# Kernel optimization log

Hardware: AMD Instinct MI355X
Metric: run time of the kernel (lower is better)

Reference implementation:

```python
"""One inference step of a 1-layer hybrid streaming encoder (chunk-causal, CHUNK=64).

Layer: x -> RMSNorm -> ONE combined input projection whose columns are partitioned into
  [MLA q-latent (Q_LORA) | MLA kv-latent (KV_LORA) | MLA decoupled rotary key (ROPE_DIM) | Conformer-conv GLU input (2*CONV_CH)]
  head group A: multi-head latent attention (8 heads, compressed KV latent + shared rotary key),
                block-causal chunk mask
  head group B: Conformer convolution module (GLU -> causal depthwise conv width 31 -> LayerNorm over
                channels -> swish); its final pointwise projection is the shared output projection
  per-group output RMSNorm, concat [MLA 512 | conv 512] -> ONE output projection -> residual add
  -> RMSNorm -> SwiGLU FFN -> residual add; final RMSNorm.

Inputs:
  x_prompt        (BATCH, SEQ, D_MODEL)            first chunks, positions 0..SEQ-1
  x_sample        (DEC_BATCH, DEC_SEQ, D_MODEL)    next frames, positions PAST_LEN..PAST_LEN+DEC_SEQ-1
  cache_kv_latent (DEPTH, DEC_BATCH, PAST_LEN, KV_LORA)  normalised compressed KV latent rows
  cache_k_rope    (DEPTH, DEC_BATCH, PAST_LEN, ROPE_DIM) rotated decoupled rotary key rows
  state_conv      (DEPTH, DEC_BATCH, CONV_W-1, CONV_CH)  last 30 GLU-output rows (depthwise conv input)
  then the weights.
Returns the tuple
  (y_prompt      (BATCH, SEQ, D_MODEL),
   y_sample      (DEC_BATCH, DEC_SEQ, D_MODEL),
   new_kv_prompt (DEPTH, BATCH, SEQ, KV_LORA),
   new_kr_prompt (DEPTH, BATCH, SEQ, ROPE_DIM),
   new_cv_prompt (DEPTH, BATCH, CONV_W-1, CONV_CH),
   new_kv_sample (DEPTH, DEC_BATCH, DEC_SEQ, KV_LORA),
   new_kr_sample (DEPTH, DEC_BATCH, DEC_SEQ, ROPE_DIM),
   new_cv_sample (DEPTH, DEC_BATCH, CONV_W-1, CONV_CH))
"""
import math
import jax, jax.numpy as jnp
from jax import lax

D_MODEL = 1024
BATCH = 8
SEQ = 2048
DEPTH = 1
DEC_BATCH = 16
DEC_SEQ = 16
PAST_LEN = 4096

CHUNK = 64
Q_BLOCK = 128
MIX_WIDTH = D_MODEL
MLA_HEADS = 8
NOPE_DIM = 64
ROPE_DIM = 32
V_DIM = 64
MLA_WIDTH = MLA_HEADS * V_DIM
Q_LORA = 384
KV_LORA = 256
ROPE_THETA = 10000.0
ATTN_SCALE = 1.0 / math.sqrt(NOPE_DIM + ROPE_DIM)
CONV_CH = MIX_WIDTH - MLA_WIDTH
CONV_W = 31
CONV_STATE = CONV_W - 1
D_FF = -(-8 * D_MODEL // (3 * 256)) * 256
IN_WIDTH = Q_LORA + KV_LORA + ROPE_DIM + 2 * CONV_CH
EPS = 1e-6


def rms_norm(x, g):
    xf = x.astype(jnp.float32)
    y = xf * lax.rsqrt(jnp.mean(xf * xf, axis=-1, keepdims=True) + EPS)
    return y.astype(x.dtype) * g


def layer_norm(x, g, b):
    xf = x.astype(jnp.float32)
    mu = jnp.mean(xf, axis=-1, keepdims=True)
    xc = xf - mu
    y = xc * lax.rsqrt(jnp.mean(xc * xc, axis=-1, keepdims=True) + EPS)
    return y.astype(x.dtype) * g + b


def rope_angles(pos):
    inv = 1.0 / (ROPE_THETA ** (jnp.arange(0, ROPE_DIM, 2, dtype=jnp.float32) / ROPE_DIM))
    ang = pos.astype(jnp.float32)[:, None] * inv[None, :]
    return jnp.cos(ang), jnp.sin(ang)


def apply_rope(x, cos, sin):
    xf = x.astype(jnp.float32)
    x1, x2 = xf[..., : ROPE_DIM // 2], xf[..., ROPE_DIM // 2:]
    return jnp.concatenate([x1 * cos - x2 * sin, x2 * cos + x1 * sin], axis=-1).astype(x.dtype)


def latent_attend(q_lat, q_pe, c_kv, k_pe, mask):
    s = (jnp.einsum('bqhc,bkc->bhqk', q_lat, c_kv)
         + jnp.einsum('bqhr,bkr->bhqk', q_pe, k_pe)).astype(jnp.float32) * ATTN_SCALE
    if mask is not None:
        s = jnp.where(mask, s, -1e30)
    p = jax.nn.softmax(s, axis=-1).astype(c_kv.dtype)
    return jnp.einsum('bhqk,bkc->bqhc', p, c_kv)


def token_mixers(hn, pos, ckv_past, kpe_past, conv_past,
                 w_in, g_q, w_uq, g_kv, w_uk, w_uv, w_dw, b_dw, g_cn, b_cn, g_om, g_oc, w_out):
    B, S, _ = hn.shape
    proj = hn @ w_in
    cq, ckv, kpe, conv_in = jnp.split(
        proj, [Q_LORA, Q_LORA + KV_LORA, Q_LORA + KV_LORA + ROPE_DIM], axis=-1)
    cos, sin = rope_angles(pos)
    q = (rms_norm(cq, g_q) @ w_uq).reshape(B, S, MLA_HEADS, NOPE_DIM + ROPE_DIM)
    q_nope, q_pe = q[..., :NOPE_DIM], q[..., NOPE_DIM:]
    q_pe = apply_rope(q_pe, cos[:, None, :], sin[:, None, :])
    q_lat = jnp.einsum('bshd,chd->bshc', q_nope, w_uk)
    ckv = rms_norm(ckv, g_kv)
    kpe = apply_rope(kpe, cos, sin)
    a, gate = jnp.split(conv_in, 2, axis=-1)
    u = a * jax.nn.sigmoid(gate)
    if ckv_past is None:
        nb = S // Q_BLOCK
        k_chunk = jnp.arange(S) // CHUNK

        def block(args):
            qi, ql, qp = args
            q_chunk = (qi * Q_BLOCK + jnp.arange(Q_BLOCK)) // CHUNK
            mask = k_chunk[None, :] <= q_chunk[:, None]
            return latent_attend(ql, qp, ckv, kpe, mask)

        qlb = q_lat.reshape(B, nb, Q_BLOCK, MLA_HEADS, KV_LORA).swapaxes(0, 1)
        qpb = q_pe.reshape(B, nb, Q_BLOCK, MLA_HEADS, ROPE_DIM).swapaxes(0, 1)
        o_lat = lax.map(block, (jnp.arange(nb), qlb, qpb))
        o_lat = o_lat.swapaxes(0, 1).reshape(B, S, MLA_HEADS, KV_LORA)
        conv_full = jnp.pad(u, ((0, 0), (CONV_STATE, 0), (0, 0)))
    else:
        keys_c = jnp.concatenate([ckv_past, ckv], axis=1)
        keys_r = jnp.concatenate([kpe_past, kpe], axis=1)
        o_lat = latent_attend(q_lat, q_pe, keys_c, keys_r, None)
        conv_full = jnp.concatenate([conv_past, u], axis=1)
    o_mla = jnp.einsum('bshc,chd->bshd', o_lat, w_uv).reshape(B, S, MLA_WIDTH)
    dw = lax.conv_general_dilated(conv_full, w_dw[:, None, :], (1,), 'VALID',
                                  dimension_numbers=('NWC', 'WIO', 'NWC'),
                                  feature_group_count=CONV_CH) + b_dw
    conv_out = jax.nn.silu(layer_norm(dw, g_cn, b_cn))
    mixed = jnp.concatenate([rms_norm(o_mla, g_om), rms_norm(conv_out, g_oc)], axis=-1) @ w_out
    new_conv = conv_full[:, -CONV_STATE:]
    return mixed, ckv, kpe, new_conv


def encoder_layer(x, pos, ckv_past, kpe_past, conv_past, ln_mix, ln_ffn, w_gate, w_up, w_down, mix_params):
    mixed, ckv, kpe, new_conv = token_mixers(rms_norm(x, ln_mix), pos, ckv_past, kpe_past, conv_past, *mix_params)
    h = x + mixed
    f = rms_norm(h, ln_ffn)
    h = h + (jax.nn.silu(f @ w_gate) * (f @ w_up)) @ w_down
    return h, ckv, kpe, new_conv


def setup_inputs(seed: int = 0) -> dict:
    key = jax.random.key(seed)
    ks = jax.random.split(key, 32)
    n = lambda k, shape, s: jax.random.normal(k, shape, jnp.float32) * s
    gain = lambda k, shape: 1.0 + 0.05 * jax.random.normal(k, shape, jnp.float32)
    return {
        "x_prompt": n(ks[0], (BATCH, SEQ, D_MODEL), 1.0),
        "x_sample": n(ks[1], (DEC_BATCH, DEC_SEQ, D_MODEL), 1.0),
        "cache_kv_latent": n(ks[2], (DEPTH, DEC_BATCH, PAST_LEN, KV_LORA), 1.0),
        "cache_k_rope": n(ks[3], (DEPTH, DEC_BATCH, PAST_LEN, ROPE_DIM), 1.0),
        "state_conv": n(ks[4], (DEPTH, DEC_BATCH, CONV_STATE, CONV_CH), 0.5),
        "ln_mix": gain(ks[5], (DEPTH, D_MODEL)),
        "w_in": n(ks[6], (DEPTH, D_MODEL, IN_WIDTH), D_MODEL ** -0.5),
        "g_q": gain(ks[7], (DEPTH, Q_LORA)),
        "w_uq": n(ks[8], (DEPTH, Q_LORA, MLA_HEADS * (NOPE_DIM + ROPE_DIM)), Q_LORA ** -0.5),
        "g_kv": gain(ks[9], (DEPTH, KV_LORA)),
        "w_uk": n(ks[10], (DEPTH, KV_LORA, MLA_HEADS, NOPE_DIM), KV_LORA ** -0.5),
        "w_uv": n(ks[11], (DEPTH, KV_LORA, MLA_HEADS, V_DIM), KV_LORA ** -0.5),
        "w_dw": n(ks[12], (DEPTH, CONV_W, CONV_CH), CONV_W ** -0.5),
        "b_dw": n(ks[13], (DEPTH, CONV_CH), 0.02),
        "g_cn": gain(ks[14], (DEPTH, CONV_CH)),
        "b_cn": n(ks[15], (DEPTH, CONV_CH), 0.02),
        "g_om": gain(ks[16], (DEPTH, MLA_WIDTH)),
        "g_oc": gain(ks[17], (DEPTH, CONV_CH)),
        "w_out": n(ks[18], (DEPTH, MIX_WIDTH, D_MODEL), MIX_WIDTH ** -0.5),
        "ln_ffn": gain(ks[19], (DEPTH, D_MODEL)),
        "w_gate": n(ks[20], (DEPTH, D_MODEL, D_FF), D_MODEL ** -0.5),
        "w_up": n(ks[21], (DEPTH, D_MODEL, D_FF), D_MODEL ** -0.5),
        "w_down": n(ks[22], (DEPTH, D_FF, D_MODEL), D_FF ** -0.5),
        "g_final": gain(ks[23], (D_MODEL,)),
    }


def reference(x_prompt, x_sample, cache_kv_latent, cache_k_rope, state_conv,
              ln_mix, w_in, g_q, w_uq, g_kv, w_uk, w_uv, w_dw, b_dw, g_cn, b_cn, g_om, g_oc,
              w_out, ln_ffn, w_gate, w_up, w_down, g_final):
    past_len = cache_kv_latent.shape[2]
    pos_p = jnp.arange(x_prompt.shape[1])
    pos_s = past_len + jnp.arange(x_sample.shape[1])
    hp, hs = x_prompt, x_sample
    kv_p, kr_p, cv_p, kv_s, kr_s, cv_s = [], [], [], [], [], []
    for l in range(DEPTH):
        mix_params = (w_in[l], g_q[l], w_uq[l], g_kv[l], w_uk[l], w_uv[l], w_dw[l], b_dw[l],
                      g_cn[l], b_cn[l], g_om[l], g_oc[l], w_out[l])
        hp, a, b, c = encoder_layer(hp, pos_p, None, None, None, ln_mix[l], ln_ffn[l],
                                    w_gate[l], w_up[l], w_down[l], mix_params)
        kv_p.append(a); kr_p.append(b); cv_p.append(c)
        hs, a, b, c = encoder_layer(hs, pos_s, cache_kv_latent[l], cache_k_rope[l], state_conv[l],
                                    ln_mix[l], ln_ffn[l], w_gate[l], w_up[l], w_down[l], mix_params)
        kv_s.append(a); kr_s.append(b); cv_s.append(c)
    y_prompt = rms_norm(hp, g_final)
    y_sample = rms_norm(hs, g_final)
    return (y_prompt, y_sample,
            jnp.stack(kv_p), jnp.stack(kr_p), jnp.stack(cv_p),
            jnp.stack(kv_s), jnp.stack(kr_s), jnp.stack(cv_s))
```

## Files before the change

kernel.hip:

```cpp
#include <hip/hip_runtime.h>
#include <hip/hip_bf16.h>
#include <cstdio>
#include <cstdint>
#include <cmath>
#define LAS __attribute__((address_space(3)))
#define GAS __attribute__((address_space(1)))

constexpr int DM = 1024, NBATCH = 8, SEQ = 2048, SBATCH = 16, SSEQ = 16, PAST = 4096;
constexpr int TP = NBATCH * SEQ, TS = SBATCH * SSEQ, T = TP + TS;
constexpr int QL = 384, KVL = 256, RD = 32, CC = 512, INW = 1696, NH = 8, DFF = 2816, CW = 31, CST = 30;
constexpr int N1 = 1792, NQ = 768, NKV = 1024, NGU = 2 * DFF;
constexpr float EPS = 1e-6f;
constexpr float QSCALE = 0.10206207261596575f * 1.4426950408889634f;
constexpr int NPOS = SEQ + SSEQ;
constexpr size_t O_Y = 0, O_KVP = (size_t)T * DM, O_KRP = O_KVP + (size_t)TP * KVL, O_CVP = O_KRP + (size_t)TP * RD,
                 O_KVS = O_CVP + (size_t)NBATCH * CST * CC, O_KRS = O_KVS + (size_t)TS * KVL, O_CVS = O_KRS + (size_t)TS * RD, O_END = O_CVS + (size_t)SBATCH * CST * CC;
__device__ __forceinline__ int posidx(int row) { return row < TP ? (row & (SEQ - 1)) : SEQ + ((row - TP) & (SSEQ - 1)); }

namespace pg8 {
#define PG8_LAS __attribute__((address_space(3)))
typedef unsigned short bf16_t;
typedef short bf16x8 __attribute__((ext_vector_type(8)));
typedef float f32x4 __attribute__((ext_vector_type(4)));
typedef unsigned u32x4 __attribute__((ext_vector_type(4)));
constexpr int BM = 256, BK = 64, HALF = 128, HTB = HALF * BK * 2  , STAGE_BYTES = 8 * HTB, NXCD = 8, WGM = 8;

__host__ __device__ __forceinline__ int lds_byte(int r, int c) { const int st = (r >> 4) * 2 + (c >> 5), rr = r & 15, cc = c & 31, ob = rr * 64 + cc * 2; return st * 1024 + (ob ^ (((ob >> 9) & 1) << 5)); }
__host__ __device__ __forceinline__ void stage_rc(int b, int& R, int& C) { const int st = b / 1024, sb = b % 1024, swz = sb ^ (((sb >> 9) & 1) << 5); R = (st >> 1) * 16 + swz / 64; C = (st & 1) * 32 + (swz % 64) / 2; }
__host__ __device__ __forceinline__ int perm32(int rho) { const int n = rho >> 4, i = rho & 15; return 8 * (i >> 2) + 4 * n + (i & 3); }

struct Unit { int pm, pn; };
struct Gemm { const bf16_t* A; const bf16_t* Bt; int M, N, K; };

struct StaticOrder {
    int nM, nN, nwg, G, c;
    __host__ __device__ void init(int M, int N, int G_, int c_) { nM = M / BM; nN = N / BM; nwg = nM * nN; G = G_; c = c_; }
    __host__ __device__ bool next(int i, Unit& u) const {
        const long L = (long)i * G + c; if (L >= nwg) return false;
        int wgid = (int)L; { const int q = nwg / NXCD, r = nwg % NXCD, xcd = wgid % NXCD, off = wgid / NXCD; wgid = (xcd < r ? xcd * (q + 1) : r * (q + 1) + (xcd - r) * q) + off; }
        const int nig = WGM * nN, gid = wgid / nig, fm = gid * WGM, gsz = (nM - fm) < WGM ? (nM - fm) : WGM;
        u.pm = fm + ((wgid % nig) % gsz); u.pn = (wgid % nig) / gsz; return true;
    }
    __device__ __forceinline__ void a_ready(const Unit&) const {}
    __device__ __forceinline__ void done(const Unit&) const {}
};


__device__ __forceinline__ unsigned cvt_pk_bf16(float lo, float hi) { unsigned r; asm volatile("v_cvt_pk_bf16_f32 %0, %1, %2" : "=v"(r) : "v"(lo), "v"(hi)); return r; }
__device__ __forceinline__ u32x4 pack8(f32x4 a, f32x4 b) { u32x4 w; w.x = cvt_pk_bf16(a[0], a[1]); w.y = cvt_pk_bf16(a[2], a[3]); w.z = cvt_pk_bf16(b[0], b[1]); w.w = cvt_pk_bf16(b[2], b[3]); return w; }
__device__ __forceinline__ float sq4(f32x4 v) { return (v[0] * v[0] + v[1] * v[1]) + (v[2] * v[2] + v[3] * v[3]); }
__device__ __forceinline__ float sigm(float x) { return __builtin_amdgcn_rcpf(1.f + __builtin_amdgcn_exp2f(-1.4426950408889634f * x)); }
__device__ __forceinline__ f32x4 sigm4(f32x4 x) { return (f32x4){sigm(x[0]), sigm(x[1]), sigm(x[2]), sigm(x[3])}; }
__device__ __forceinline__ void rope4(const float* tab, f32x4& x1, f32x4& x2) {
    const f32x4 t0 = *(const f32x4*)tab, t1 = *(const f32x4*)(tab + 4);
    const f32x4 c = {t0[0], t0[2], t1[0], t1[2]}, s = {t0[1], t0[3], t1[1], t1[3]};
    const f32x4 y1 = x1 * c - x2 * s, y2 = x2 * c + x1 * s; x1 = y1; x2 = y2;
}

struct EpiBf16 {
    static constexpr bool PERM = true, AFTER_DRAIN = false;
    bf16_t* O; int ldc; int split_cols; size_t split_stride;
    __device__ __forceinline__ void operator()(const f32x4 (&acc)[2][2][4][2], const Unit& u, int wr, int wc, int fr, int fq) const {
        const int row0 = u.pm * BM + wr * 64 + fr; int colt = u.pn * BM; bf16_t* base = O;
        if (split_cols) { const int t = colt / split_cols; base += (size_t)t * split_stride; colt -= t * split_cols; }
        const int col0 = colt + wc * 32 + 8 * fq;
#pragma unroll
        for (int ai = 0; ai < 2; ++ai)
#pragma unroll
            for (int m = 0; m < 4; ++m) { bf16_t* rowp = base + (size_t)(row0 + ai * HALF + m * 16) * ldc + col0;
#pragma unroll
                for (int bj = 0; bj < 2; ++bj) *(u32x4*)(rowp + bj * HALF) = pack8(acc[ai][bj][m][0], acc[ai][bj][m][1]); }
    }
};

struct EpiProj {
    static constexpr bool PERM = true, AFTER_DRAIN = false;
    bf16_t *CKVN, *CQ, *KPE, *U; float* out; float* ssq_q; const float* g_kv; const float* rope; PG8_LAS float* ex;
    __device__ __forceinline__ void operator()(const f32x4 (&acc)[2][2][4][2], const Unit& u, int wr, int wc, int fr, int fq) const {
        const bool smp = (u.pm == TP / BM);
        const int rl0 = wr * 64 + fr;
        if (u.pn == 0) {
#pragma unroll
            for (int ai = 0; ai < 2; ++ai)
#pragma unroll
                for (int m = 0; m < 4; ++m) { float s = 0.f;
#pragma unroll
                    for (int bj = 0; bj < 2; ++bj) s += sq4(acc[ai][bj][m][0]) + sq4(acc[ai][bj][m][1]);
                    s += __shfl_xor(s, 16); s += __shfl_xor(s, 32);
                    if (fq == 0) ex[(ai * HALF + rl0 + m * 16) * 4 + wc] = s; }
            asm volatile("s_waitcnt lgkmcnt(0)" ::: "memory"); __builtin_amdgcn_s_barrier(); asm volatile("" ::: "memory");
            const int c0 = wc * 32 + 8 * fq;
            f32x4 g[2][2];
#pragma unroll
            for (int bj = 0; bj < 2; ++bj)
#pragma unroll
                for (int n = 0; n < 2; ++n) g[bj][n] = *(const f32x4*)(g_kv + c0 + bj * HALF + 4 * n);
            float* okv = smp ? out + O_KVS : out + O_KVP + (size_t)u.pm * BM * KVL;
#pragma unroll
            for (int ai = 0; ai < 2; ++ai)
#pragma unroll
                for (int m = 0; m < 4; ++m) { const int rl = ai * HALF + rl0 + m * 16; const f32x4 e = *(const PG8_LAS f32x4*)(ex + rl * 4);
                    const float r = rsqrtf(((e[0] + e[1]) + (e[2] + e[3])) * (1.0f / KVL) + EPS);
                    float* of = okv + (size_t)rl * KVL + c0; bf16_t* ob = CKVN + ((size_t)u.pm * BM + rl) * KVL + c0;
#pragma unroll
                    for (int bj = 0; bj < 2; ++bj) { const f32x4 v0 = acc[ai][bj][m][0] * r * g[bj][0], v1 = acc[ai][bj][m][1] * r * g[bj][1];
                        *(f32x4*)(of + bj * HALF) = v0; *(f32x4*)(of + bj * HALF + 4) = v1; *(u32x4*)(ob + bj * HALF) = pack8(v0, v1); } }
        } else if (u.pn <= 2) {
            const int nbj = (u.pn == 1) ? 2 : 1;
            const int cq0 = (u.pn - 1) * BM + wc * 32 + 8 * fq;
#pragma unroll
            for (int ai = 0; ai < 2; ++ai)
#pragma unroll
                for (int m = 0; m < 4; ++m) { const size_t row = (size_t)u.pm * BM + ai * HALF + rl0 + m * 16; float s = 0.f;
#pragma unroll
                    for (int bj = 0; bj < 2; ++bj) if (bj < nbj) { const f32x4 v0 = acc[ai][bj][m][0], v1 = acc[ai][bj][m][1]; s += sq4(v0) + sq4(v1);
                        *(u32x4*)(CQ + row * QL + cq0 + bj * HALF) = pack8(v0, v1); }
                    s += __shfl_xor(s, 16); s += __shfl_xor(s, 32);
                    if (fq == 0) atomicAdd(ssq_q + row, s);
                    if (u.pn == 2 && wc == 0) { f32x4 x1 = acc[ai][1][m][0], x2 = acc[ai][1][m][1];
                        rope4(rope + ((size_t)posidx((int)row) * 16 + 4 * fq) * 2, x1, x2);
                        float* okr = smp ? out + O_KRS + (row - TP) * RD : out + O_KRP + row * RD;
                        *(f32x4*)(okr + 4 * fq) = x1; *(f32x4*)(okr + 16 + 4 * fq) = x2; *(u32x4*)(KPE + row * RD + 8 * fq) = pack8(x1, x2); } }
        } else {
            const int cu = (u.pn - 3) * HALF + wc * 32 + 8 * fq;
            const bool cvp = !smp && ((u.pm & 7) == 7);
#pragma unroll
            for (int ai = 0; ai < 2; ++ai)
#pragma unroll
                for (int m = 0; m < 4; ++m) { const int rl = ai * HALF + rl0 + m * 16; const size_t row = (size_t)u.pm * BM + rl;
                    const f32x4 u0 = acc[ai][0][m][0] * sigm4(acc[ai][1][m][0]), u1 = acc[ai][0][m][1] * sigm4(acc[ai][1][m][1]);
                    *(u32x4*)(U + row * CC + cu) = pack8(u0, u1);
                    if (smp) { const int r = rl, b = r >> 4, s = r & 15; float* o = out + O_CVS + ((size_t)b * CST + (CST - SSEQ) + s) * CC + cu; *(f32x4*)o = u0; *(f32x4*)(o + 4) = u1; }
                    else if (cvp && rl >= BM - CST) { float* o = out + O_CVP + ((size_t)(u.pm >> 3) * CST + (rl - (BM - CST))) * CC + cu; *(f32x4*)o = u0; *(f32x4*)(o + 4) = u1; } }
        }
    }
};

struct EpiQ {
    static constexpr bool PERM = true, AFTER_DRAIN = false;
    bf16_t* Q; const float* ssq_q; const float* rope;
    __device__ __forceinline__ void operator()(const f32x4 (&acc)[2][2][4][2], const Unit& u, int wr, int wc, int fr, int fq) const {
#pragma unroll
        for (int ai = 0; ai < 2; ++ai)
#pragma unroll
            for (int m = 0; m < 4; ++m) { const size_t row = (size_t)u.pm * BM + ai * HALF + wr * 64 + m * 16 + fr;
                const float rq = rsqrtf(ssq_q[row] * (1.0f / QL) + EPS) * QSCALE; const float* tab = rope + (size_t)posidx((int)row) * 32;
#pragma unroll
                for (int bj = 0; bj < 2; ++bj) { const int c0 = u.pn * BM + bj * HALF + wc * 32 + 8 * fq; const int gi = (c0 >> 3) % 12;
                    f32x4 v0 = acc[ai][bj][m][0] * rq, v1 = acc[ai][bj][m][1] * rq;
                    const int g = gi >= 8 ? gi - 8 : 0; f32x4 y1 = v0, y2 = v1; rope4(tab + g * 8, y1, y2);
                    if (gi >= 8) { v0 = y1; v1 = y2; }
                    *(u32x4*)(Q + row * NQ + c0) = pack8(v0, v1); }
                asm volatile("" ::: "memory"); }
    }
};

struct EpiWo {
    static constexpr bool PERM = true, AFTER_DRAIN = false;
    const float* xp; const float* xs; float* Y; bf16_t* HB; float* ssq_h;
    __device__ __forceinline__ void operator()(const f32x4 (&acc)[2][2][4][2], const Unit& u, int wr, int wc, int fr, int fq) const {
        const bool smp = (u.pm == TP / BM);
#pragma unroll
        for (int ai = 0; ai < 2; ++ai)
#pragma unroll
            for (int m = 0; m < 4; ++m) { const size_t row = (size_t)u.pm * BM + ai * HALF + wr * 64 + m * 16 + fr;
                const float* xr = smp ? xs + (row - TP) * DM : xp + row * DM; float s = 0.f;
#pragma unroll
                for (int bj = 0; bj < 2; ++bj) { const int c0 = u.pn * BM + bj * HALF + wc * 32 + 8 * fq;
                    const f32x4 h0 = *(const f32x4*)(xr + c0) + acc[ai][bj][m][0], h1 = *(const f32x4*)(xr + c0 + 4) + acc[ai][bj][m][1];
                    *(f32x4*)(Y + row * DM + c0) = h0; *(f32x4*)(Y + row * DM + c0 + 4) = h1; *(u32x4*)(HB + row * DM + c0) = pack8(h0, h1);
                    s += sq4(h0) + sq4(h1); }
                s += __shfl_xor(s, 16); s += __shfl_xor(s, 32);
                if (fq == 0) atomicAdd(ssq_h + row, s);
                asm volatile("" ::: "memory"); }
    }
};

struct EpiGU {
    static constexpr bool PERM = true, AFTER_DRAIN = false;
    bf16_t* ACT; const float* ssq_h;
    __device__ __forceinline__ void operator()(const f32x4 (&acc)[2][2][4][2], const Unit& u, int wr, int wc, int fr, int fq) const {
        const int c0 = u.pn * HALF + wc * 32 + 8 * fq;
#pragma unroll
        for (int ai = 0; ai < 2; ++ai)
#pragma unroll
            for (int m = 0; m < 4; ++m) { const size_t row = (size_t)u.pm * BM + ai * HALF + wr * 64 + m * 16 + fr;
                const float r = rsqrtf(ssq_h[row] * (1.0f / DM) + EPS);
                const f32x4 g0 = acc[ai][0][m][0] * r, g1 = acc[ai][0][m][1] * r, u0 = acc[ai][1][m][0] * r, u1 = acc[ai][1][m][1] * r;
                *(u32x4*)(ACT + row * DFF + c0) = pack8(g0 * sigm4(g0) * u0, g1 * sigm4(g1) * u1);
                asm volatile("" ::: "memory"); }
    }
};

struct EpiDown {
    static constexpr bool PERM = true, AFTER_DRAIN = false;
    float* Y;
    __device__ __forceinline__ void operator()(const f32x4 (&acc)[2][2][4][2], const Unit& u, int wr, int wc, int fr, int fq) const {
#pragma unroll
        for (int ai = 0; ai < 2; ++ai)
#pragma unroll
            for (int m = 0; m < 4; ++m) { const size_t row = (size_t)u.pm * BM + ai * HALF + wr * 64 + m * 16 + fr;
#pragma unroll
                for (int bj = 0; bj < 2; ++bj) { float* p = Y + row * DM + u.pn * BM + bj * HALF + wc * 32 + 8 * fq;
                    const f32x4 y0 = *(const f32x4*)p + acc[ai][bj][m][0], y1 = *(const f32x4*)(p + 4) + acc[ai][bj][m][1];
                    *(f32x4*)p = y0; *(f32x4*)(p + 4) = y1; }
                asm volatile("" ::: "memory"); }
    }
};

template <class Epi, class Sched, bool ALIGN_EPI = false, bool SP2 = false>
__device__ __forceinline__ void gemm_phase(PG8_LAS unsigned char* lds, const Gemm g, const Sched& S, const Epi& E) {
    int tid_ = threadIdx.x; asm volatile("" : "+v"(tid_));
    const int tid = tid_, wid = __builtin_amdgcn_readfirstlane(tid >> 6), lane = tid & 63, wr = wid >> 2, wc = wid & 3, fr = lane & 15, fq = lane >> 4;
    int K_ = g.K; asm volatile("" : "+s"(K_));
    const int K = K_, nt = K / BK;
    unsigned voffA[2], voffB[2];
#pragma unroll
    for (int i = 0; i < 2; ++i) { int R, C; stage_rc(tid * 16 + i * 8192, R, C); const int Rb = Epi::PERM ? ((R & ~31) + perm32(R & 31)) : R;
        voffA[i] = (unsigned)(R * K + C) * 2u; voffB[i] = (unsigned)(Rb * K + C) * 2u; }
    const size_t kstep = (size_t)(BK * 2);
    const size_t hstep = (size_t)HALF * K * 2;
    const size_t tstep = 2 * hstep;
    const unsigned ldsw = (unsigned)wid * 1024u;
    const int aoff = lds_byte(wr * 64 + fr, fq * 8), boff = lds_byte(wc * 32 + fr, fq * 8);
#define PG8_SA(b, h) (((b) * 2 + (h)) * HTB)
#define PG8_SB(b, h) ((4 + (b) * 2 + (h)) * HTB)
#define PG8_STAGE(bufoff, gbase, voff) do { _Pragma("unroll") for (int _i = 0; _i < 2; ++_i) \
        __builtin_amdgcn_global_load_lds((const unsigned*)((const char*)(gbase) + (voff)[_i]), (PG8_LAS unsigned*)(lds + (bufoff) + ldsw + _i * 8192), 16, 0, 0); } while (0)
#define PG8_LDA(dst, b, h) do { _Pragma("unroll") for (int m = 0; m < 4; ++m) _Pragma("unroll") for (int k = 0; k < 2; ++k) dst[m][k] = *(const PG8_LAS bf16x8*)(lds + PG8_SA(b, h) + aoff + m * 2048 + k * 1024); } while (0)
#define PG8_LDB(dst, b, h) do { _Pragma("unroll") for (int n = 0; n < 2; ++n) _Pragma("unroll") for (int k = 0; k < 2; ++k) dst[n][k] = *(const PG8_LAS bf16x8*)(lds + PG8_SB(b, h) + boff + n * 2048 + k * 1024); } while (0)
#define PG8_MMA(ai, bj, At, Bt) do { __builtin_amdgcn_s_setprio(1); _Pragma("unroll") for (int m = 0; m < 4; ++m) _Pragma("unroll") for (int n = 0; n < 2; ++n) _Pragma("unroll") for (int k = 0; k < 2; ++k) \
        acc[ai][bj][m][n] = __builtin_amdgcn_mfma_f32_16x16x32_bf16(Bt[n][k], At[m][k], acc[ai][bj][m][n], 0, 0, 0); __builtin_amdgcn_s_setprio(0); } while (0)
#define PG8_WAIT_V(n) asm volatile("s_waitcnt vmcnt(" #n ")" ::: "memory")
#define PG8_WAIT_L(n) asm volatile("s_waitcnt lgkmcnt(" #n ")" ::: "memory")
#define PG8_BAR __builtin_amdgcn_s_barrier()
#define PG8_SCHED __builtin_amdgcn_sched_barrier(0)
    Unit cur, nxt; int ui = 0;
    if (!S.next(0, cur)) return;
    f32x4 acc[2][2][4][2];
#pragma unroll
    for (int a = 0; a < 2; ++a)
#pragma unroll
        for (int b = 0; b < 2; ++b)
#pragma unroll
            for (int m = 0; m < 4; ++m)
#pragma unroll
                for (int n = 0; n < 2; ++n) acc[a][b][m][n] = (f32x4){0.f, 0.f, 0.f, 0.f};
    bf16x8 At[4][2], B0[2][2], B1[2][2];
    const char* cA = (const char*)g.A + (size_t)cur.pm * tstep; const char* cB = (const char*)g.Bt + (size_t)cur.pn * tstep;
    S.a_ready(cur);
    if constexpr (SP2) {
        PG8_STAGE(PG8_SB(0, 0), cB, voffB); PG8_STAGE(PG8_SB(0, 1), cB + hstep, voffB); PG8_STAGE(PG8_SA(0, 0), cA, voffA); PG8_STAGE(PG8_SA(0, 1), cA + hstep, voffA);
        if (wr == 1) PG8_BAR;
        PG8_WAIT_V(2); PG8_BAR;
        PG8_STAGE(PG8_SB(1, 0), cB + kstep, voffB); PG8_STAGE(PG8_SA(1, 0), cA + kstep, voffA); PG8_STAGE(PG8_SB(1, 1), cB + hstep + kstep, voffB);
        PG8_WAIT_V(6); PG8_BAR;
    } else {
        PG8_STAGE(PG8_SB(0, 0), cB, voffB); PG8_STAGE(PG8_SA(0, 0), cA, voffA); PG8_STAGE(PG8_SB(0, 1), cB + hstep, voffB); PG8_STAGE(PG8_SA(0, 1), cA + hstep, voffA);
        if (wr == 1) PG8_BAR;
        PG8_WAIT_V(4); PG8_BAR;
        PG8_STAGE(PG8_SB(1, 0), cB + kstep, voffB); PG8_STAGE(PG8_SA(1, 0), cA + kstep, voffA); PG8_STAGE(PG8_SB(1, 1), cB + hstep + kstep, voffB);
        PG8_WAIT_V(6); PG8_BAR;
    }
    for (;;) {
        const bool has_next = S.next(ui + 1, nxt);
        const char* nA = has_next ? (const char*)g.A + (size_t)nxt.pm * tstep : cA; const char* nB = has_next ? (const char*)g.Bt + (size_t)nxt.pn * tstep : cB;
        for (int t = 0; t < nt; t += 2) {
            const bool last = (t == nt - 2);
            const char* a1 = cA + (size_t)(t + 1) * kstep;
            const char* a2 = last ? nA : cA + (size_t)(t + 2) * kstep; const char* b2 = last ? nB : cB + (size_t)(t + 2) * kstep;
            const char* a3 = a2 + kstep; const char* b3 = b2 + kstep;
            if (last && has_next) S.a_ready(nxt);
            if constexpr (SP2) {
            PG8_LDB(B0, 0, 0); PG8_LDB(B1, 0, 1); PG8_SCHED; PG8_LDA(At, 0, 0); PG8_STAGE(PG8_SA(1, 1), a1 + hstep, voffA);
            PG8_WAIT_V(8); PG8_WAIT_L(0); PG8_BAR; PG8_MMA(0, 0, At, B0); PG8_MMA(0, 1, At, B1); PG8_BAR; PG8_SCHED;
            PG8_LDA(At, 0, 1); PG8_STAGE(PG8_SB(0, 0), b2, voffB); PG8_STAGE(PG8_SB(0, 1), b2 + hstep, voffB); PG8_STAGE(PG8_SA(0, 0), a2, voffA);
            PG8_WAIT_V(8); PG8_WAIT_L(0); PG8_BAR; PG8_MMA(1, 0, At, B0); PG8_MMA(1, 1, At, B1); PG8_BAR; PG8_SCHED;
            PG8_LDB(B0, 1, 0); PG8_LDB(B1, 1, 1); PG8_SCHED; PG8_LDA(At, 1, 0); PG8_STAGE(PG8_SA(0, 1), a2 + hstep, voffA);
            PG8_WAIT_V(8); PG8_WAIT_L(0); PG8_BAR; PG8_MMA(0, 0, At, B0); PG8_MMA(0, 1, At, B1); PG8_BAR; PG8_SCHED;
            PG8_LDA(At, 1, 1); PG8_STAGE(PG8_SB(1, 0), b3, voffB); PG8_STAGE(PG8_SB(1, 1), b3 + hstep, voffB); PG8_STAGE(PG8_SA(1, 0), a3, voffA);
            PG8_WAIT_V(8); PG8_WAIT_L(0); PG8_BAR; PG8_MMA(1, 0, At, B0); PG8_MMA(1, 1, At, B1); PG8_BAR; PG8_SCHED;
            } else {
            PG8_LDB(B0, 0, 0); PG8_SCHED; PG8_LDA(At, 0, 0); PG8_STAGE(PG8_SA(1, 1), a1 + hstep, voffA);
            PG8_WAIT_L(8); PG8_BAR; PG8_WAIT_L(0); PG8_MMA(0, 0, At, B0); PG8_BAR; PG8_SCHED;
            PG8_LDB(B1, 0, 1); PG8_STAGE(PG8_SB(0, 0), b2, voffB);
            PG8_BAR; PG8_WAIT_L(0); PG8_MMA(0, 1, At, B1); PG8_BAR;
            PG8_LDA(At, 0, 1); PG8_STAGE(PG8_SA(0, 0), a2, voffA);
            PG8_BAR; PG8_WAIT_L(0); PG8_MMA(1, 0, At, B0); PG8_BAR; PG8_SCHED;
            PG8_STAGE(PG8_SB(0, 1), b2 + hstep, voffB);
            PG8_WAIT_V(6); PG8_BAR; PG8_MMA(1, 1, At, B1); PG8_BAR;
            PG8_LDB(B0, 1, 0); PG8_SCHED; PG8_LDA(At, 1, 0); PG8_STAGE(PG8_SA(0, 1), a2 + hstep, voffA);
            PG8_WAIT_L(8); PG8_BAR; PG8_WAIT_L(0); PG8_MMA(0, 0, At, B0); PG8_BAR; PG8_SCHED;
            PG8_LDB(B1, 1, 1); PG8_STAGE(PG8_SB(1, 0), b3, voffB);
            PG8_BAR; PG8_WAIT_L(0); PG8_MMA(0, 1, At, B1); PG8_BAR;
            PG8_LDA(At, 1, 1); PG8_STAGE(PG8_SA(1, 0), a3, voffA);
            PG8_BAR; PG8_WAIT_L(0); PG8_MMA(1, 0, At, B0); PG8_BAR; PG8_SCHED;
            PG8_STAGE(PG8_SB(1, 1), b3 + hstep, voffB);
            PG8_WAIT_V(6); PG8_BAR; PG8_MMA(1, 1, At, B1); PG8_BAR;
            }
        }
        if constexpr (ALIGN_EPI) { if (wr == 0) PG8_BAR; }
        if constexpr (!Epi::AFTER_DRAIN) { int t2 = tid; asm volatile("" : "+v"(t2)); const int fr2 = t2 & 15, fq2 = (t2 >> 4) & 3;
            E(acc, cur, wr, wc, fr2, fq2); S.done(cur); }
        if (!has_next) break;
#pragma unroll
        for (int a = 0; a < 2; ++a)
#pragma unroll
            for (int b = 0; b < 2; ++b)
#pragma unroll
                for (int m = 0; m < 4; ++m)
#pragma unroll
                    for (int n = 0; n < 2; ++n) acc[a][b][m][n] = (f32x4){0.f, 0.f, 0.f, 0.f};
        cur = nxt; cA = nA; cB = nB; ++ui;
        if constexpr (ALIGN_EPI) { if (wr == 1) PG8_BAR; }
    }
    PG8_WAIT_V(0);
    if constexpr (!ALIGN_EPI) { if (wr == 0) PG8_BAR; }
    PG8_BAR;
    if constexpr (Epi::AFTER_DRAIN) { E.fused(acc, cur, wr, wc, fr, fq, lds, wid, lane); S.done(cur); }
#undef PG8_SA
#undef PG8_SB
#undef PG8_STAGE
#undef PG8_LDA
#undef PG8_LDB
#undef PG8_MMA
#undef PG8_WAIT_V
#undef PG8_WAIT_L
#undef PG8_BAR
#undef PG8_SCHED
}
}
namespace att {
using bf16x8 = __attribute__((ext_vector_type(8))) short;
using s16x4 = __attribute__((ext_vector_type(4))) short;
using f32x16 = __attribute__((ext_vector_type(16))) float;
using f32x4 = __attribute__((ext_vector_type(4))) float;
using u32x4 = __attribute__((ext_vector_type(4))) unsigned;
using u32x2 = __attribute__((ext_vector_type(2))) unsigned;
typedef unsigned short bf16;
typedef LAS char* lptr;
typedef short v4i16_t __attribute__((ext_vector_type(4)));
#define SBAR() __builtin_amdgcn_sched_barrier(0)
__device__ __forceinline__ int crow(int r, int hi) { return (r & 3) + 8 * (r >> 2) + 4 * hi; }
__device__ __forceinline__ void glds16(const void* gsrc, unsigned lds_dst) { unsigned keep;
    asm volatile("s_mov_b32 %0, m0\n\ts_mov_b32 m0, %2\n\ts_nop 0\n\tglobal_load_lds_dwordx4 %1, off\n\ts_mov_b32 m0, %0" : "=&s"(keep) : "v"(gsrc), "s"(lds_dst) : "memory"); }
__device__ __forceinline__ float max3f(float a, float b, float c) { float r; asm("v_max3_f32 %0, %1, %2, %3" : "=v"(r) : "v"(a), "v"(b), "v"(c)); return r; }
__device__ __forceinline__ float max2f(float a, float b) { float r; asm("v_max_f32_e32 %0, %1, %2" : "=v"(r) : "v"(a), "v"(b)); return r; }
typedef float f32x2_t __attribute__((ext_vector_type(2))); typedef __bf16 bf16x2_t __attribute__((ext_vector_type(2)));
__device__ __forceinline__ unsigned cvtpk_s(float lo, float hi) { f32x2_t v = {lo, hi}; bf16x2_t b = __builtin_convertvector(v, bf16x2_t); return __builtin_bit_cast(unsigned, b); }
__device__ __forceinline__ unsigned short f2bf(float f) { unsigned u = __builtin_bit_cast(unsigned, f); return (unsigned short)((u + 0x7fffu + ((u >> 16) & 1u)) >> 16); }
__device__ __forceinline__ float wave_sum(float v) {
#pragma unroll
    for (int o = 1; o < 64; o <<= 1) v += __shfl_xor(v, o);
    return v;
}
#define WAIT_ALL_BAR() asm volatile("s_waitcnt vmcnt(0) lgkmcnt(0)\n\ts_barrier" ::: "memory")

constexpr int KSLOT = 12288, VSLOT = 8192;
constexpr int L_K = 0, L_V = 2 * KSLOT, L_WS = L_V + 2 * VSLOT, L_OST = L_WS + 8 * 256, L_END = L_OST + 8 * 4096;

__device__ __forceinline__ void qkt6(f32x16& p0, f32x16& p1, const char* Kslot, const bf16x8* qr, int r32, int hi) {
    const char* kb = Kslot + hi * 1024 + r32 * 16;
    const f32x16 z = f32x16{};
#pragma unroll
    for (int d0 = 0; d0 < 6; ++d0) {
        const bf16x8 b0 = *reinterpret_cast<const bf16x8*>(kb + d0 * 2048);
        const bf16x8 b1 = *reinterpret_cast<const bf16x8*>(kb + d0 * 2048 + 512);
        if (d0 == 0) { p0 = __builtin_amdgcn_mfma_f32_32x32x16_bf16(b0, qr[0], z, 0, 0, 0); p1 = __builtin_amdgcn_mfma_f32_32x32x16_bf16(b1, qr[0], z, 0, 0, 0); }
        else { p0 = __builtin_amdgcn_mfma_f32_32x32x16_bf16(b0, qr[d0], p0, 0, 0, 0); p1 = __builtin_amdgcn_mfma_f32_32x32x16_bf16(b1, qr[d0], p1, 0, 0, 0); } }
}
__device__ __forceinline__ float rowmax(const f32x16& p0, const f32x16& p1) {
    float a = max3f(p0[0], p0[1], p1[0]), b = max3f(p0[2], p0[3], p1[1]); a = max3f(a, p1[2], p1[3]);
#pragma unroll
    for (int r = 4; r < 16; r += 4) { a = max3f(a, p0[r], p0[r + 1]); b = max3f(b, p0[r + 2], p0[r + 3]); a = max3f(a, p1[r], p1[r + 1]); b = max3f(b, p1[r + 2], p1[r + 3]); }
    const float m = max2f(a, b);
    auto rr = __builtin_amdgcn_permlane32_swap(__float_as_uint(m), __float_as_uint(m), false, false);
    return max2f(__uint_as_float(rr[0]), __uint_as_float(rr[1]));
}
__device__ __forceinline__ void pv(f32x16* o, int vb, bf16x8 pa0, bf16x8 pa1, bf16x8 pa2, bf16x8 pa3) {
#pragma unroll
    for (int d0 = 0; d0 < 2; ++d0) { s16x4 lo[4], hi[4];
#pragma unroll
        for (int ks = 0; ks < 4; ++ks) {
            asm volatile("ds_read_b64_tr_b16 %0,%1 offset:%c2" : "=&v"(lo[ks]) : "v"(vb), "i"(d0 * 4096 + ks * 1024) : "memory");
            asm volatile("ds_read_b64_tr_b16 %0,%1 offset:%c2" : "=&v"(hi[ks]) : "v"(vb), "i"(d0 * 4096 + ks * 1024 + 512) : "memory"); }
        asm volatile("s_waitcnt lgkmcnt(0)" ::: "memory"); SBAR();
#define PK(k) (bf16x8){lo[k][0], lo[k][1], lo[k][2], lo[k][3], hi[k][0], hi[k][1], hi[k][2], hi[k][3]}
        o[d0] = __builtin_amdgcn_mfma_f32_32x32x16_bf16(pa0, PK(0), o[d0], 0, 0, 0);
        o[d0] = __builtin_amdgcn_mfma_f32_32x32x16_bf16(pa1, PK(1), o[d0], 0, 0, 0);
        o[d0] = __builtin_amdgcn_mfma_f32_32x32x16_bf16(pa2, PK(2), o[d0], 0, 0, 0);
        o[d0] = __builtin_amdgcn_mfma_f32_32x32x16_bf16(pa3, PK(3), o[d0], 0, 0, 0);
#undef PK
    }
}

__device__ __forceinline__ void prompt_unit(int b, int h, int qb, const bf16* Q, const bf16* __restrict__ KN, const bf16* __restrict__ KPE, const bf16* __restrict__ V, bf16* O, char* shm) {
    int tid_ = threadIdx.x; asm volatile("" : "+v"(tid_)); const int tid = tid_, lane = tid & 63, r32 = lane & 31, hi = lane >> 5; const int wid = __builtin_amdgcn_readfirstlane(tid >> 6);
    const long rowbase = (long)b * SEQ; const int q0 = qb * 256;
    const bf16* Qw = Q + (rowbase + q0 + wid * 32) * NQ + h * 96;
    const unsigned lds0 = (unsigned)(uintptr_t)shm;
    float* wsf = (float*)(shm + L_WS) + wid * 64;
    const bf16* ksrc = KN + (rowbase + lane) * 512 + h * 64 + wid * 8;
    const bf16* psrc = KPE + (rowbase + lane) * RD + (wid & 3) * 8;
    const bf16* vsrc = V + (rowbase + 16 * (wid & 3) + (lane >> 2)) * 512 + h * 64 + (wid >> 2) * 32 + (lane & 3) * 8;
    const unsigned kdst = lds0 + L_K + wid * 1024, pdst = lds0 + L_K + (8 + (wid & 3)) * 1024, vdst = lds0 + L_V + wid * 1024;
#define DMA_KV(t, sl) do { glds16(ksrc + (long)(t) * 64 * 512, (unsigned)__builtin_amdgcn_readfirstlane(kdst + (sl) * KSLOT)); \
        if (wid < 4) glds16(psrc + (long)(t) * 64 * RD, (unsigned)__builtin_amdgcn_readfirstlane(pdst + (sl) * KSLOT)); \
        glds16(vsrc + (long)(t) * 64 * 512, (unsigned)__builtin_amdgcn_readfirstlane(vdst + (sl) * VSLOT)); } while (0)
    const int vb0 = (int)(lds0 + L_V) + ((lane >> 4) & 1) * 32 + (lane & 3) * 8 + (4 * hi + ((lane & 15) >> 2)) * 64;
    const char* Kbase = shm + L_K;
    const int NT = 4 * qb + 4, nvis = 4 * qb + (wid >> 1) + 1;
    DMA_KV(0, 0);
    bf16x8 qr[6];
#pragma unroll
    for (int d0 = 0; d0 < 6; ++d0) qr[d0] = *reinterpret_cast<const bf16x8*>(&Qw[(long)r32 * NQ + d0 * 16 + hi * 8]);
    float m = -1e30f, l = 0.f; f32x16 o[2]; o[0] = f32x16{}; o[1] = f32x16{};
    WAIT_ALL_BAR();
    for (int t = 0; t < NT; ++t) {
        const int cur = t & 1;
        if (t + 1 < NT) DMA_KV(t + 1, cur ^ 1);
        if (t < nvis) {
            f32x16 p0, p1;
            qkt6(p0, p1, Kbase + cur * KSLOT, qr, r32, hi);
            const float rm = rowmax(p0, p1);
            const float mn = __builtin_fmaxf(m, rm); const float f = __builtin_amdgcn_exp2f(m - mn); m = mn;
            float sacc = 0.f;
#pragma unroll
            for (int r = 0; r < 16; ++r) { p0[r] = __builtin_amdgcn_exp2f(p0[r] - mn); p1[r] = __builtin_amdgcn_exp2f(p1[r] - mn); sacc += p0[r] + p1[r]; }
            l = l * f + sacc;
            if (__any(f != 1.0f)) {
                if (hi == 0) wsf[r32] = f;
                asm volatile("s_waitcnt lgkmcnt(0)" ::: "memory");
#pragma unroll
                for (int r = 0; r < 16; ++r) { const float fr_ = wsf[crow(r, hi)]; o[0][r] *= fr_; o[1][r] *= fr_; }
            }
            u32x4 pw0 = {cvtpk_s(p0[0], p0[1]), cvtpk_s(p0[2], p0[3]), cvtpk_s(p0[4], p0[5]), cvtpk_s(p0[6], p0[7])};
            u32x4 pw1 = {cvtpk_s(p0[8], p0[9]), cvtpk_s(p0[10], p0[11]), cvtpk_s(p0[12], p0[13]), cvtpk_s(p0[14], p0[15])};
            u32x4 pw2 = {cvtpk_s(p1[0], p1[1]), cvtpk_s(p1[2], p1[3]), cvtpk_s(p1[4], p1[5]), cvtpk_s(p1[6], p1[7])};
            u32x4 pw3 = {cvtpk_s(p1[8], p1[9]), cvtpk_s(p1[10], p1[11]), cvtpk_s(p1[12], p1[13]), cvtpk_s(p1[14], p1[15])};
            pv(o, vb0 + cur * VSLOT, __builtin_bit_cast(bf16x8, pw0), __builtin_bit_cast(bf16x8, pw1), __builtin_bit_cast(bf16x8, pw2), __builtin_bit_cast(bf16x8, pw3));
        }
        WAIT_ALL_BAR();
    }
    { auto rr = __builtin_amdgcn_permlane32_swap(__float_as_uint(l), __float_as_uint(l), false, false); l = __uint_as_float(rr[0]) + __uint_as_float(rr[1]); }
    if (hi == 0) wsf[32 + r32] = l;
    asm volatile("s_waitcnt lgkmcnt(0)" ::: "memory");
    float rli[16];
#pragma unroll
    for (int r = 0; r < 16; ++r) rli[r] = __builtin_amdgcn_rcpf(wsf[32 + crow(r, hi)]);
    bf16* Ow = O + (rowbase + q0 + wid * 32) * 512 + h * 64;
    { bf16* stg = (bf16*)(shm + L_OST) + wid * 2048;
#pragma unroll
        for (int r = 0; r < 16; ++r) { const int orow = crow(r, hi);
#pragma unroll
            for (int d0 = 0; d0 < 2; ++d0) stg[orow * 64 + d0 * 32 + r32] = f2bf(o[d0][r] * rli[r]); }
        asm volatile("s_waitcnt lgkmcnt(0)" ::: "memory");
#pragma unroll
        for (int i = 0; i < 4; ++i) { const int row = i * 8 + (lane >> 3), ch = lane & 7; const u32x4 v = *(const u32x4*)(stg + row * 64 + ch * 8); *(u32x4*)(Ow + (long)row * 512 + ch * 8) = v; } }
    asm volatile("s_waitcnt lgkmcnt(0)\n\ts_barrier" ::: "memory");
#undef DMA_KV
}

constexpr int DQS = 592, D_QL = 0, D_KT = 128 * DQS, D_END = D_KT + 64 * DQS;
__device__ __forceinline__ void decode_unit(int b, int sp, const bf16* Q, const bf16* __restrict__ WUKn, const float* __restrict__ cache_kv, const float* __restrict__ cache_kr,
                                            const bf16* __restrict__ CKVN, const bf16* __restrict__ KPE, float* PART, float* ML, lptr shm) {
    int tid_ = threadIdx.x; asm volatile("" : "+v"(tid_)); const int tid = tid_, lane = tid & 63, fr = lane & 15, g = lane >> 4; const int w = __builtin_amdgcn_readfirstlane(tid >> 6);
    const lptr QLp = shm + D_QL, KTp = shm + D_KT;
    const float* kc = cache_kv + ((size_t)b * PAST + (size_t)sp * 256) * KVL; const float* kr = cache_kr + ((size_t)b * PAST + (size_t)sp * 256) * RD;
    f32x4 pre[9];
#define DEC_LOAD(t) do { const float* kc_ = kc + (size_t)(t) * 64 * KVL + tid * 4; _Pragma("unroll") for (int i_ = 0; i_ < 8; ++i_) pre[i_] = *(const f32x4*)(kc_ + i_ * 2048); \
        pre[8] = *(const f32x4*)(kr + (size_t)(t) * 64 * RD + tid * 4); } while (0)
#define DEC_STORE() do { _Pragma("unroll") for (int i_ = 0; i_ < 8; ++i_) { u32x2 w_; w_.x = cvtpk_s(pre[i_][0], pre[i_][1]); w_.y = cvtpk_s(pre[i_][2], pre[i_][3]); \
            *(LAS u32x2*)(KTp + ((tid >> 6) + 8 * i_) * DQS + (tid & 63) * 8) = w_; } \
        { const int a_ = tid & 7; u32x2 w_; w_.x = cvtpk_s(pre[8][0], pre[8][1]); w_.y = cvtpk_s(pre[8][2], pre[8][3]); \
            *(LAS u32x2*)(KTp + (tid >> 3) * DQS + 512 + 16 * (a_ & 3) + 8 * (a_ >> 2)) = w_; } } while (0)
    DEC_LOAD(0);
    __syncthreads();
    const bf16* qrow = Q + ((size_t)TP + b * SSEQ + fr) * NQ + w * 96;
    *(LAS u32x4*)(QLp + (16 * w + fr) * DQS + 512 + 16 * g) = *(const u32x4*)(qrow + 64 + 8 * g);
    { const bf16x8 qf0 = *(const bf16x8*)(qrow + 8 * g), qf1 = *(const bf16x8*)(qrow + 32 + 8 * g);
#pragma unroll 4
        for (int cb = 0; cb < 16; ++cb) { const bf16* wr_ = WUKn + (size_t)(16 * cb + fr) * 512 + w * 64 + 8 * g;
            f32x4 a = {0.f, 0.f, 0.f, 0.f};
            a = __builtin_amdgcn_mfma_f32_16x16x32_bf16(*(const bf16x8*)wr_, qf0, a, 0, 0, 0);
            a = __builtin_amdgcn_mfma_f32_16x16x32_bf16(*(const bf16x8*)(wr_ + 32), qf1, a, 0, 0, 0);
            u32x2 w_; w_.x = cvtpk_s(a[0], a[1]); w_.y = cvtpk_s(a[2], a[3]);
            *(LAS u32x2*)(QLp + (16 * w + fr) * DQS + (16 * cb + 4 * g) * 2) = w_; } }
    DEC_STORE();
    __syncthreads();
    const int NT = 4 + (sp == 15 ? 1 : 0);
    float m = -1e30f, l = 0.f; f32x4 o[16];
#pragma unroll
    for (int cb = 0; cb < 16; ++cb) o[cb] = (f32x4){0.f, 0.f, 0.f, 0.f};
    for (int t = 0; t < NT; ++t) {
        if (t + 1 < 4) DEC_LOAD(t + 1);
        f32x4 s[4];
#pragma unroll
        for (int kb = 0; kb < 4; ++kb) s[kb] = (f32x4){0.f, 0.f, 0.f, 0.f};
#pragma unroll
        for (int ds = 0; ds < 9; ++ds) { const bf16x8 qf = *(const LAS bf16x8*)(QLp + (16 * w + fr) * DQS + (32 * ds + 8 * g) * 2);
#pragma unroll
            for (int kb = 0; kb < 4; ++kb) { const bf16x8 kf = *(const LAS bf16x8*)(KTp + (16 * kb + fr) * DQS + (32 * ds + 8 * g) * 2);
                s[kb] = __builtin_amdgcn_mfma_f32_16x16x32_bf16(kf, qf, s[kb], 0, 0, 0); } }
        if (t == 4) { s[1] = (f32x4){-1e30f, -1e30f, -1e30f, -1e30f}; s[2] = s[1]; s[3] = s[1]; }
        float rm = __builtin_fmaxf(__builtin_fmaxf(s[0][0], s[0][1]), __builtin_fmaxf(s[0][2], s[0][3]));
#pragma unroll
        for (int kb = 1; kb < 4; ++kb) rm = __builtin_fmaxf(rm, __builtin_fmaxf(__builtin_fmaxf(s[kb][0], s[kb][1]), __builtin_fmaxf(s[kb][2], s[kb][3])));
        rm = __builtin_fmaxf(rm, __shfl_xor(rm, 16)); rm = __builtin_fmaxf(rm, __shfl_xor(rm, 32));
        const float mn = __builtin_fmaxf(m, rm), f = __builtin_amdgcn_exp2f(m - mn); m = mn;
        float ls = 0.f;
#pragma unroll
        for (int kb = 0; kb < 4; ++kb)
#pragma unroll
            for (int i = 0; i < 4; ++i) { s[kb][i] = __builtin_amdgcn_exp2f(s[kb][i] - mn); ls += s[kb][i]; }
        l = l * f + ls;
#pragma unroll
        for (int cb = 0; cb < 16; ++cb) o[cb] *= f;
        u32x4 pw[2];
#pragma unroll
        for (int s2 = 0; s2 < 2; ++s2) pw[s2] = (u32x4){cvtpk_s(s[2 * s2][0], s[2 * s2][1]), cvtpk_s(s[2 * s2][2], s[2 * s2][3]), cvtpk_s(s[2 * s2 + 1][0], s[2 * s2 + 1][1]), cvtpk_s(s[2 * s2 + 1][2], s[2 * s2 + 1][3])};
#pragma unroll
        for (int cb = 0; cb < 16; ++cb)
#pragma unroll
            for (int s2 = 0; s2 < 2; ++s2) { const lptr va = KTp + (32 * s2 + 4 * g + (fr >> 2)) * DQS + (16 * cb + 4 * (fr & 3)) * 2;
                const s16x4 lo = __builtin_bit_cast(s16x4, __builtin_amdgcn_ds_read_tr16_b64_v4i16((LAS v4i16_t*)va));
                const s16x4 hh = __builtin_bit_cast(s16x4, __builtin_amdgcn_ds_read_tr16_b64_v4i16((LAS v4i16_t*)(va + 16 * DQS)));
                const bf16x8 vf = {lo[0], lo[1], lo[2], lo[3], hh[0], hh[1], hh[2], hh[3]};
                o[cb] = __builtin_amdgcn_mfma_f32_16x16x32_bf16(vf, __builtin_bit_cast(bf16x8, pw[s2]), o[cb], 0, 0, 0); }
        __syncthreads();
        if (t + 1 < NT) {
            if (t + 1 < 4) { DEC_STORE(); }
            else {
                for (int idx = tid; idx < 16 * 36; idx += 512) { const int key = idx / 36, ch = idx - key * 36; const size_t row = (size_t)TP + b * SSEQ + key;
                    const u32x4 v = (ch < 32) ? *(const u32x4*)(CKVN + row * KVL + ch * 8) : *(const u32x4*)(KPE + row * RD + (ch - 32) * 8);
                    *(LAS u32x4*)(KTp + key * DQS + ch * 16) = v; }
                for (int idx = tid; idx < 48 * 37; idx += 512) { const int key = 16 + idx / 37, ch = idx % 37; *(LAS u32x4*)(KTp + key * DQS + ch * 16) = (u32x4){0u, 0u, 0u, 0u}; }
            }
        }
        __syncthreads();
    }
    l += __shfl_xor(l, 16); l += __shfl_xor(l, 32);
    const size_t prow = ((size_t)(b * 16 + sp) * 128 + 16 * w + fr);
#pragma unroll
    for (int cb = 0; cb < 16; ++cb) *(f32x4*)(PART + prow * 256 + 16 * cb + 4 * g) = o[cb];
    if (g == 0) { ML[prow * 2] = m; ML[prow * 2 + 1] = l; }
#undef DEC_LOAD
#undef DEC_STORE
}

__device__ __forceinline__ void combine_item(int b, int tok, const float* PART, const float* ML, const bf16* __restrict__ Wkv_t, bf16* OMLA, lptr shm) {
    int tid_ = threadIdx.x; asm volatile("" : "+v"(tid_)); const int tid = tid_, lane = tid & 63; const int h = __builtin_amdgcn_readfirstlane(tid >> 6);
    LAS float* OL = (LAS float*)shm;
    float mv[16], lv[16], M = -1e30f;
#pragma unroll
    for (int s = 0; s < 16; ++s) { const size_t pr = ((size_t)(b * 16 + s) * 128 + 16 * h + tok); mv[s] = ML[pr * 2]; lv[s] = ML[pr * 2 + 1]; M = __builtin_fmaxf(M, mv[s]); }
    f32x4 acc = {0.f, 0.f, 0.f, 0.f}; float L = 0.f;
#pragma unroll
    for (int s = 0; s < 16; ++s) { const size_t pr = ((size_t)(b * 16 + s) * 128 + 16 * h + tok); const float wgt = __builtin_amdgcn_exp2f(mv[s] - M);
        L += wgt * lv[s]; acc += *(const f32x4*)(PART + pr * 256 + 4 * lane) * wgt; }
    const float rl = 1.0f / L;
    __syncthreads();
    *(LAS f32x4*)(OL + h * 256 + 4 * lane) = acc * rl;
    __syncthreads();
    const bf16* wrow = Wkv_t + (size_t)(512 + h * 64 + lane) * KVL;
    float sum = 0.f;
#pragma unroll 4
    for (int c8 = 0; c8 < 32; ++c8) { const u32x4 wv = *(const u32x4*)(wrow + c8 * 8); const f32x4 o0 = *(const LAS f32x4*)(OL + h * 256 + c8 * 8), o1 = *(const LAS f32x4*)(OL + h * 256 + c8 * 8 + 4);
        sum += o0[0] * __uint_as_float(wv.x << 16) + o0[1] * __uint_as_float(wv.x & 0xffff0000u) + o0[2] * __uint_as_float(wv.y << 16) + o0[3] * __uint_as_float(wv.y & 0xffff0000u)
             + o1[0] * __uint_as_float(wv.z << 16) + o1[1] * __uint_as_float(wv.z & 0xffff0000u) + o1[2] * __uint_as_float(wv.w << 16) + o1[3] * __uint_as_float(wv.w & 0xffff0000u); }
    OMLA[((size_t)TP + b * SSEQ + tok) * 512 + h * 64 + lane] = f2bf(sum);
}

constexpr int M_UH = 0, M_WDW = 62 * 1024, M_END = M_WDW + 31 * 2048;
template <int NR> __device__ __forceinline__ void mix_rows(lptr UH, const LAS float* WDW, int lrow0, size_t grow0, const float* bdw, const float* gcn, const float* bcn,
                                                           const bf16* __restrict__ OMLA, bf16* MIX, int lane) {
    float acc[NR][8];
#pragma unroll
    for (int r = 0; r < NR; ++r)
#pragma unroll
        for (int e = 0; e < 8; ++e) acc[r][e] = bdw[e];
#pragma unroll 1
    for (int j = 0; j < CW; ++j) {
        const f32x4 w0 = *(const LAS f32x4*)(WDW + j * 512 + 8 * lane), w1 = *(const LAS f32x4*)(WDW + j * 512 + 8 * lane + 4);
#pragma unroll
        for (int r = 0; r < NR; ++r) { const u32x4 uv = *(const LAS u32x4*)(UH + (lrow0 + r + j) * 1024 + 16 * lane);
            acc[r][0] += __uint_as_float(uv.x << 16) * w0[0]; acc[r][1] += __uint_as_float(uv.x & 0xffff0000u) * w0[1];
            acc[r][2] += __uint_as_float(uv.y << 16) * w0[2]; acc[r][3] += __uint_as_float(uv.y & 0xffff0000u) * w0[3];
            acc[r][4] += __uint_as_float(uv.z << 16) * w1[0]; acc[r][5] += __uint_as_float(uv.z & 0xffff0000u) * w1[1];
            acc[r][6] += __uint_as_float(uv.w << 16) * w1[2]; acc[r][7] += __uint_as_float(uv.w & 0xffff0000u) * w1[3]; }
    }
#pragma unroll
    for (int r = 0; r < NR; ++r) {
        float s = 0.f;
#pragma unroll
        for (int e = 0; e < 8; ++e) s += acc[r][e];
        const float mu = wave_sum(s) * (1.0f / CC);
        float q = 0.f;
#pragma unroll
        for (int e = 0; e < 8; ++e) { acc[r][e] -= mu; q += acc[r][e] * acc[r][e]; }
        const float rs = rsqrtf(wave_sum(q) * (1.0f / CC) + EPS);
        float q2 = 0.f;
#pragma unroll
        for (int e = 0; e < 8; ++e) { const float ln = acc[r][e] * rs * gcn[e] + bcn[e]; const float co = ln * __builtin_amdgcn_rcpf(1.f + __builtin_amdgcn_exp2f(-1.4426950408889634f * ln)); acc[r][e] = co; q2 += co * co; }
        const float r2 = rsqrtf(wave_sum(q2) * (1.0f / CC) + EPS);
        const size_t row = grow0 + r;
        u32x4 ov; ov.x = cvtpk_s(acc[r][0] * r2, acc[r][1] * r2); ov.y = cvtpk_s(acc[r][2] * r2, acc[r][3] * r2); ov.z = cvtpk_s(acc[r][4] * r2, acc[r][5] * r2); ov.w = cvtpk_s(acc[r][6] * r2, acc[r][7] * r2);
        *(u32x4*)(MIX + row * DM + 512 + 8 * lane) = ov;
        const u32x4 om = *(const u32x4*)(OMLA + row * 512 + 8 * lane);
        float x[8] = {__uint_as_float(om.x << 16), __uint_as_float(om.x & 0xffff0000u), __uint_as_float(om.y << 16), __uint_as_float(om.y & 0xffff0000u),
                      __uint_as_float(om.z << 16), __uint_as_float(om.z & 0xffff0000u), __uint_as_float(om.w << 16), __uint_as_float(om.w & 0xffff0000u)};
        float q3 = 0.f;
#pragma unroll
        for (int e = 0; e < 8; ++e) q3 += x[e] * x[e];
        const float r3 = rsqrtf(wave_sum(q3) * (1.0f / 512.0f) + EPS);
        u32x4 o2; o2.x = cvtpk_s(x[0] * r3, x[1] * r3); o2.y = cvtpk_s(x[2] * r3, x[3] * r3); o2.z = cvtpk_s(x[4] * r3, x[5] * r3); o2.w = cvtpk_s(x[6] * r3, x[7] * r3);
        *(u32x4*)(MIX + row * DM + 8 * lane) = o2;
    }
}
#undef SBAR
}

constexpr int NWAVES = 8;
#ifndef MK_N_LAUNCHES
#define MK_N_LAUNCHES 1
#endif
constexpr int NPHASE = 10;
constexpr int N_LAUNCHES = MK_N_LAUNCHES;

constexpr size_t MiB = 1u << 20;
constexpr size_t WS_CTL = 0, CTL_ZERO_BYTES = 512 * 1024;
constexpr size_t WS_W1 = 1 * MiB, WS_WQ = 5 * MiB, WS_WKV = 6 * MiB, WS_WO = 7 * MiB, WS_WGU = 9 * MiB, WS_WD = 20 * MiB, WS_WUKN = 25 * MiB + 512 * 1024, WS_ROPE = 26 * MiB;
constexpr size_t WS_XN = 27 * MiB, WS_MIX = WS_XN, WS_CQ = 60 * MiB, WS_CKVN = 73 * MiB, WS_KPE = 82 * MiB, WS_U = 84 * MiB, WS_Q = 101 * MiB, WS_ACT = 27 * MiB;
constexpr size_t WS_KN = 126 * MiB, WS_V = 142 * MiB, WS_OMLA = 158 * MiB, WS_HB = 175 * MiB, WS_PART = 208 * MiB, WS_ML = 240 * MiB, WS_END = 241 * MiB;
static_assert(WS_W1 + (size_t)N1 * DM * 2 <= WS_WQ && WS_WQ + (size_t)NQ * QL * 2 <= WS_WKV && WS_WKV + (size_t)NKV * KVL * 2 <= WS_WO && WS_WO + (size_t)DM * DM * 2 <= WS_WGU &&
              WS_WGU + (size_t)NGU * DM * 2 <= WS_WD && WS_WD + (size_t)DM * DFF * 2 <= WS_WUKN && WS_WUKN + (size_t)KVL * 512 * 2 <= WS_ROPE && WS_ROPE + (size_t)NPOS * 16 * 8 <= WS_XN, "weight map");
static_assert(WS_XN + (size_t)T * DM * 2 <= WS_CQ && WS_CQ + (size_t)T * QL * 2 <= WS_CKVN && WS_CKVN + (size_t)T * KVL * 2 <= WS_KPE && WS_KPE + (size_t)T * RD * 2 <= WS_U &&
              WS_U + (size_t)T * CC * 2 <= WS_Q && WS_Q + (size_t)T * NQ * 2 <= WS_KN && WS_ACT + (size_t)T * DFF * 2 <= WS_KN && WS_KN + (size_t)TP * 512 * 2 <= WS_V &&
              WS_V + (size_t)TP * 512 * 2 <= WS_OMLA && WS_OMLA + (size_t)T * 512 * 2 <= WS_HB && WS_HB + (size_t)T * DM * 2 <= WS_PART && WS_PART + (size_t)256 * 128 * 256 * 4 <= WS_ML &&
              WS_ML + (size_t)256 * 128 * 2 * 4 <= WS_END, "activation map");
constexpr int CW_TMO = 0, CW_CODE = 1, CW_BAR = 4096, CW_SSQ_Q = 16384, CW_SSQ_H = CW_SSQ_Q + T;
static_assert((size_t)(CW_SSQ_H + T) * 4 <= CTL_ZERO_BYTES, "CTL words inside the memset region");
constexpr int RING_OFF = 0, RING_BYTES = 131072, EX_OFF = RING_BYTES, LDSCTL_OFF = EX_OFF + 4096, MISC_OFF = LDSCTL_OFF + 320, LDS_BYTES = 147456;
static_assert(MISC_OFF + 128 <= LDS_BYTES && att::L_END <= RING_BYTES && att::D_END <= RING_BYTES && att::M_END <= RING_BYTES, "LDS map");

typedef unsigned short bf16;
typedef unsigned v4u __attribute__((ext_vector_type(4)));
typedef float f32x4 __attribute__((ext_vector_type(4)));
typedef GAS unsigned gu32;
#define RLX_AGENT __ATOMIC_RELAXED, __HIP_MEMORY_SCOPE_AGENT
#define LDS_WAIT() asm volatile("s_waitcnt lgkmcnt(0)" ::: "memory")
#define VM_WAIT() asm volatile("s_waitcnt vmcnt(0)" ::: "memory")
__device__ __forceinline__ unsigned f2bf(float f) { unsigned u = __builtin_bit_cast(unsigned, f); return (u + 0x7fffu + ((u >> 16) & 1u)) >> 16; }
__device__ __forceinline__ unsigned pk2(float lo, float hi) { return f2bf(lo) | (f2bf(hi) << 16); }

#define XB_TMO      128
#define XB_XCNT(j)  (256  + 64 * (j))
#define XB_XSUB(j)  (1280 + 64 * (j))
#define XB_XGEN(j)  (2304 + 64 * (j))
#define XB_TOP      3328
#define XB_TOPGEN   3392
#define XCD_BAR_WORDS 3456
#define XB_SPIN_CAP (1u << 18)

__device__ __forceinline__ unsigned xb_ld(unsigned* p)              { return __hip_atomic_load(p, __ATOMIC_RELAXED, __HIP_MEMORY_SCOPE_AGENT); }
__device__ __forceinline__ unsigned xb_add(unsigned* p, unsigned v) { return __hip_atomic_fetch_add(p, v, __ATOMIC_RELAXED, __HIP_MEMORY_SCOPE_AGENT); }
__device__ __forceinline__ unsigned xb_xcc_id() { return (unsigned)__builtin_amdgcn_s_getreg((3 << 11) | 20) & 0xFu; }
#define XB_SPIN(cond, bar) do { unsigned _sp = 0; while (cond) { __builtin_amdgcn_s_sleep(1); \
    if ((++_sp & 255u) == 0u) { if (xb_ld(&(bar)[XB_TMO])) break; if (_sp > XB_SPIN_CAP) { atomicAdd(&(bar)[XB_TMO], 1u); break; } } } } while (0)

struct XcdBarrier {
    unsigned* bar; unsigned x;
    volatile LAS unsigned* st;
};

__device__ __forceinline__ XcdBarrier xcd_barrier_post(unsigned* bar, volatile LAS unsigned* st) {
    XcdBarrier b; b.bar = bar; b.x = xb_xcc_id(); b.st = st;
    if (threadIdx.x == 0) (void)xb_add(&bar[XB_XCNT(b.x)], 1u);
    return b;
}
__device__ __forceinline__ void xcd_barrier_complete(unsigned* bar, unsigned x, unsigned& nloc, unsigned& nx) {
    const unsigned G = gridDim.x * gridDim.y * gridDim.z;
    unsigned sum, cnt, mine, sp = 0u;
    for (;;) {
        sum = 0u; cnt = 0u; mine = 0u;
#pragma unroll
        for (unsigned j = 0; j < 16; ++j) { const unsigned c = xb_ld(&bar[XB_XCNT(j)]); sum += c; cnt += (c > 0u) ? 1u : 0u; mine = (j == x) ? c : mine; }
        if (sum == G) break;
        __builtin_amdgcn_s_sleep(1);
        if ((++sp & 255u) == 0u) { if (xb_ld(&bar[XB_TMO])) break; if (sp > XB_SPIN_CAP) { atomicAdd(&bar[XB_TMO], 1u); break; } }
    }
    nloc = mine > 0u ? mine : 1u; nx = cnt > 0u ? cnt : 1u;
}

__device__ __forceinline__ void xcd_barrier(const XcdBarrier& b) {
    asm volatile("s_waitcnt vmcnt(0)" ::: "memory");
    __syncthreads();
    if (threadIdx.x == 0) {
        unsigned* bar = b.bar;
        __builtin_amdgcn_s_waitcnt(0);
        unsigned nloc = b.st[0], nx = b.st[1];
        if (nloc == 0u) { xcd_barrier_complete(bar, b.x, nloc, nx); b.st[0] = nloc; b.st[1] = nx; }
        const unsigned old = xb_add(&bar[XB_XSUB(b.x)], 1u);
        const unsigned gen = old / nloc;
        if (old + 1u == (gen + 1u) * nloc) {
            __builtin_amdgcn_fence(__ATOMIC_RELEASE, "agent");
            asm volatile("s_waitcnt vmcnt(0)" ::: "memory");
            const unsigned og = xb_add(&bar[XB_TOP], 1u);
            const unsigned tg = og / nx;
            if (og + 1u == (tg + 1u) * nx) xb_add(&bar[XB_TOPGEN], 1u);
            else XB_SPIN(xb_ld(&bar[XB_TOPGEN]) == tg, bar);
            __builtin_amdgcn_fence(__ATOMIC_ACQUIRE, "agent");
            xb_add(&bar[XB_XGEN(b.x)], 1u);
            asm volatile("s_waitcnt vmcnt(0)" ::: "memory");
        } else {
            XB_SPIN(xb_ld(&bar[XB_XGEN(b.x)]) == gen, bar);
            __builtin_amdgcn_fence(__ATOMIC_ACQUIRE, "agent");
            asm volatile("s_waitcnt vmcnt(0)" ::: "memory");
        }
    }
    __syncthreads();
}


template <class Src> __device__ __forceinline__ void p0_transpose_item(const Src& S, int K, bf16* WT, LAS float* scr, int item, int lane) {
    const int nblk = Src::N / 32, kb = item / nblk, nb = item % nblk, k0 = 64 * kb, n0 = 32 * nb;
#pragma unroll 8
    for (int i = 0; i < 32; ++i) { const int kk = 2 * i + (lane >> 5); scr[kk * 33 + (lane & 31)] = S.load(k0 + kk, n0 + (lane & 31)); }
    LDS_WAIT(); asm volatile("" ::: "memory");
    const int c = lane & 7;
#pragma unroll
    for (int j = 0; j < 4; ++j) { const int n = (lane >> 3) + 8 * j; const LAS float* s = scr + (8 * c) * 33 + n;
        v4u o; o.x = pk2(s[0 * 33], s[1 * 33]); o.y = pk2(s[2 * 33], s[3 * 33]); o.z = pk2(s[4 * 33], s[5 * 33]); o.w = pk2(s[6 * 33], s[7 * 33]);
        *(GAS v4u*)(WT + (size_t)(n0 + n) * K + k0 + 8 * c) = o; }
    LDS_WAIT(); asm volatile("" ::: "memory");
}
struct SrcW1 { static constexpr int N = N1; const float* w;
    __device__ __forceinline__ float load(int k, int n) const { int col;
        if (n < 256) col = QL + n;
        else if (n < 640) col = n - 256;
        else if (n < 672) { const int p = n - 640; col = QL + KVL + ((p >> 2) & 1) * 16 + 4 * (p >> 3) + (p & 3); }
        else if (n < 768) return 0.f;
        else { const int q = (n - 768) & 255, t = (n - 768) >> 8; col = QL + KVL + RD + ((q >> 7) ? CC : 0) + 128 * t + (q & 127); }
        return w[(size_t)k * INW + col]; } };
struct SrcWq { static constexpr int N = NQ; const float* w; const float* g;
    __device__ __forceinline__ float load(int k, int n) const { const int h = n / 96, r = n - h * 96; int col = h * 96 + r;
        if (r >= 64) { const int p = r - 64; col = h * 96 + 64 + ((p >> 2) & 1) * 16 + 4 * (p >> 3) + (p & 3); }
        return w[(size_t)k * NQ + col] * g[k]; } };
struct SrcWkv { static constexpr int N = NKV; const float* w;
    __device__ __forceinline__ float load(int k, int n) const { return w[(size_t)k * 512 + (n & 511)]; } };
struct SrcWo { static constexpr int N = DM; const float* w; const float* g;
    __device__ __forceinline__ float load(int k, int n) const { return w[(size_t)k * DM + n] * g[k & 511]; } };
struct SrcWgu { static constexpr int N = NGU; const float* w; const float* ln;
    __device__ __forceinline__ float load(int k, int n) const { const int t = n >> 8, q = n & 255, j = 128 * t + (q & 127); return w[(size_t)k * DFF + j] * ln[k]; } };
struct SrcWd { static constexpr int N = DM; const float* w;
    __device__ __forceinline__ float load(int k, int n) const { return w[(size_t)k * DM + n]; } };

__device__ __forceinline__ void rms_row(const float* xrow, const float* g, bf16* out_bf, float* out_f32, int lane) {
    const GAS f32x4* xr = (const GAS f32x4*)xrow + lane; const GAS f32x4* gr = (const GAS f32x4*)g + lane;
    f32x4 v[4]; float s = 0.f;
#pragma unroll
    for (int j = 0; j < 4; ++j) { v[j] = xr[64 * j]; s += (v[j].x * v[j].x + v[j].y * v[j].y) + (v[j].z * v[j].z + v[j].w * v[j].w); }
    const float r = rsqrtf(att::wave_sum(s) * (1.0f / DM) + EPS);
#pragma unroll
    for (int j = 0; j < 4; ++j) { const f32x4 o = v[j] * r * gr[64 * j];
        if (out_bf) { GAS unsigned long long* o8 = (GAS unsigned long long*)out_bf + lane; o8[64 * j] = (unsigned long long)pk2(o.x, o.y) | ((unsigned long long)pk2(o.z, o.w) << 32); }
        else ((GAS f32x4*)out_f32 + lane)[64 * j] = o; }
}

struct Args { const float* in[24]; float* out; unsigned char* ws; int ph_lo, ph_hi; };
__global__ void __launch_bounds__(NWAVES * 64, 2) mk_fwd(Args args) {
    extern __shared__ __attribute__((aligned(16))) unsigned char lds[];
    LAS unsigned char* const ldsp = (LAS unsigned char*)lds;
    volatile LAS unsigned* const MISC = (volatile LAS unsigned*)(ldsp + MISC_OFF);
    const int tid0 = threadIdx.x, wave = __builtin_amdgcn_readfirstlane(tid0 >> 6);
#define PHASE_IDS() int tid = tid0; asm volatile("" : "+v"(tid)); const int lane = tid & 63; const int gtid = (int)blockIdx.x * (NWAVES * 64) + tid; (void)lane; (void)gtid
    const int G = gridDim.x; const int vcu = (G % 8 == 0) ? ((int)blockIdx.x % 8) * (G / 8) + (int)blockIdx.x / 8 : (int)blockIdx.x;
    unsigned char* const ws = args.ws; float* const out = args.out;
    gu32* const ctl = (gu32*)(ws + WS_CTL);
    const float *x_p = args.in[0], *x_s = args.in[1], *cache_kv = args.in[2], *cache_kr = args.in[3], *st_conv = args.in[4], *ln_mix = args.in[5], *w_in = args.in[6], *g_q = args.in[7],
                *w_uq = args.in[8], *g_kv = args.in[9], *w_uk = args.in[10], *w_uv = args.in[11], *w_dw = args.in[12], *b_dw = args.in[13], *g_cn = args.in[14], *b_cn = args.in[15],
                *g_om = args.in[16], *g_oc = args.in[17], *w_out = args.in[18], *ln_ffn = args.in[19], *w_gate = args.in[20], *w_up = args.in[21], *w_down = args.in[22], *g_final = args.in[23];
    bf16 *W1t = (bf16*)(ws + WS_W1), *Wq_t = (bf16*)(ws + WS_WQ), *Wkv_t = (bf16*)(ws + WS_WKV), *Wo_t = (bf16*)(ws + WS_WO), *Wgu_t = (bf16*)(ws + WS_WGU), *Wd_t = (bf16*)(ws + WS_WD), *WUKn = (bf16*)(ws + WS_WUKN);
    float* ROPE = (float*)(ws + WS_ROPE);
    bf16 *XN = (bf16*)(ws + WS_XN), *MIX = (bf16*)(ws + WS_MIX), *CQ = (bf16*)(ws + WS_CQ), *CKVN = (bf16*)(ws + WS_CKVN), *KPE = (bf16*)(ws + WS_KPE), *U = (bf16*)(ws + WS_U), *Q = (bf16*)(ws + WS_Q),
         *ACT = (bf16*)(ws + WS_ACT), *KN = (bf16*)(ws + WS_KN), *V = (bf16*)(ws + WS_V), *OMLA = (bf16*)(ws + WS_OMLA), *HB = (bf16*)(ws + WS_HB);
    float *PART = (float*)(ws + WS_PART), *ML = (float*)(ws + WS_ML), *SSQ_Q = (float*)(ws + WS_CTL) + CW_SSQ_Q, *SSQ_H = (float*)(ws + WS_CTL) + CW_SSQ_H, *Y = out + O_Y;

    for (int u = tid0; u < (LDS_BYTES - LDSCTL_OFF) / 4; u += NWAVES * 64) ((LAS unsigned*)(ldsp + LDSCTL_OFF))[u] = 0u;
    __syncthreads();
    XcdBarrier bar; bar.bar = (unsigned*)(ctl + CW_BAR); bar.x = 0; bar.st = nullptr;
    if (N_LAUNCHES != NPHASE) bar = xcd_barrier_post((unsigned*)(ctl + CW_BAR), MISC + 8);
#define GRID_BAR() do { if (N_LAUNCHES == NPHASE) { if (tid0 == 0) __hip_atomic_store(ctl + CW_TMO, 0xBADBA0u, RLX_AGENT); } else { xcd_barrier(bar); } } while (0)
    const int lo = args.ph_lo, hi = args.ph_hi;
#define IN(k) (lo <= (k) && (k) < hi)
#define BOTH(k) (IN(k) && IN((k) + 1))
    const int gw = vcu * NWAVES + wave, NGW = G * NWAVES, NGT = G * NWAVES * 64;

    if (IN(0)) {
        PHASE_IDS();
        LAS float* scr = (LAS float*)(ldsp + RING_OFF + wave * 16384);
        constexpr int I_1 = (DM / 64) * (N1 / 32), I_Q = (QL / 64) * (NQ / 32), I_KV = (KVL / 64) * (NKV / 32), I_O = (DM / 64) * (DM / 32), I_GU = (DM / 64) * (NGU / 32), I_D = (DFF / 64) * (DM / 32);
        constexpr int NITEMS = I_1 + I_Q + I_KV + I_O + I_GU + I_D;
        for (int it = gw; it < NITEMS; it += NGW) {
            int r = it;
            if (r < I_1) { p0_transpose_item(SrcW1{w_in}, DM, W1t, scr, r, lane); continue; } r -= I_1;
            if (r < I_Q) { p0_transpose_item(SrcWq{w_uq, g_q}, QL, Wq_t, scr, r, lane); continue; } r -= I_Q;
            if (r < I_KV) { const bool second = (r % (NKV / 32)) * 32 >= 512; p0_transpose_item(SrcWkv{second ? w_uv : w_uk}, KVL, Wkv_t, scr, r, lane); continue; } r -= I_KV;
            if (r < I_O) { const bool second = (r / (DM / 32)) * 64 >= 512; p0_transpose_item(SrcWo{w_out, second ? g_oc : g_om}, DM, Wo_t, scr, r, lane); continue; } r -= I_O;
            if (r < I_GU) { const bool up = (((r % (NGU / 32)) * 32) & 255) >= 128; p0_transpose_item(SrcWgu{up ? w_up : w_gate, ln_ffn}, DM, Wgu_t, scr, r, lane); continue; } r -= I_GU;
            p0_transpose_item(SrcWd{w_down}, DFF, Wd_t, scr, r, lane);
        }
        for (int m = gw; m < T; m += NGW) rms_row(m < TP ? x_p + (size_t)m * DM : x_s + (size_t)(m - TP) * DM, ln_mix, XN + (size_t)m * DM, nullptr, lane);
        for (int i = gtid; i < NPOS * 16; i += NGT) { const int pi = i >> 4, fi = i & 15; const int pos = pi < SEQ ? pi : PAST + (pi - SEQ);
            const double ang = (double)pos * exp2(-(double)fi * 0.8304820237218406);
            ROPE[2 * i] = (float)cos(ang); ROPE[2 * i + 1] = (float)sin(ang); }
        for (int i = gtid; i < KVL * 512 / 4; i += NGT) { const f32x4 v = *(const f32x4*)(w_uk + (size_t)i * 4); *(unsigned long long*)(WUKn + (size_t)i * 4) = (unsigned long long)pk2(v.x, v.y) | ((unsigned long long)pk2(v.z, v.w) << 32); }
        for (int i = gtid; i < SBATCH * (CST - SSEQ) * CC / 4; i += NGT) { const int c4 = i % (CC / 4), r = (i / (CC / 4)) % (CST - SSEQ), b = i / ((CC / 4) * (CST - SSEQ));
            *(f32x4*)(out + O_CVS + ((size_t)b * CST + r) * CC + c4 * 4) = *(const f32x4*)(st_conv + ((size_t)b * CST + SSEQ + r) * CC + c4 * 4); }
        if (BOTH(0)) GRID_BAR();
    }
    if (IN(1)) {
        pg8::Gemm g{XN, W1t, T, N1, DM}; pg8::StaticOrder S; S.init(T, N1, G, (int)blockIdx.x);
        pg8::EpiProj E{CKVN, CQ, KPE, U, out, SSQ_Q, g_kv, ROPE, (LAS float*)(ldsp + EX_OFF)};
        pg8::gemm_phase<pg8::EpiProj, pg8::StaticOrder, true, true>(ldsp + RING_OFF, g, S, E);
        if (BOTH(1)) GRID_BAR();
    }
    if (IN(2)) {
        { pg8::Gemm g{CQ, Wq_t, T, NQ, QL}; pg8::StaticOrder S; S.init(T, NQ, G, (int)blockIdx.x);
          pg8::EpiQ E{Q, SSQ_Q, ROPE};
          pg8::gemm_phase<pg8::EpiQ, pg8::StaticOrder, true, true>(ldsp + RING_OFF, g, S, E); }
        { pg8::Gemm g{CKVN, Wkv_t, TP, NKV, KVL}; pg8::StaticOrder S; S.init(TP, NKV, G, (int)blockIdx.x);
          pg8::EpiBf16 E{KN, 512, 512, (size_t)(WS_V - WS_KN) / 2};
          pg8::gemm_phase<pg8::EpiBf16, pg8::StaticOrder, true, true>(ldsp + RING_OFF, g, S, E); }
        if (BOTH(2)) GRID_BAR();
    }
    if (IN(3)) {
        PHASE_IDS();
        for (int p = vcu; p < 256; p += G) { const int bh = p >> 2, s = p & 3;
            att::prompt_unit(bh >> 3, bh & 7, 7 - s, Q, KN, KPE, V, OMLA, (char*)lds + RING_OFF);
            att::prompt_unit(bh >> 3, bh & 7, s, Q, KN, KPE, V, OMLA, (char*)lds + RING_OFF); }
        for (int p = vcu; p < 256; p += G) att::decode_unit(p >> 4, p & 15, Q, WUKn, cache_kv, cache_kr, CKVN, KPE, PART, ML, (att::lptr)(ldsp + RING_OFF));
        if (BOTH(3)) GRID_BAR();
    }
    if (IN(4)) {
        PHASE_IDS();
        for (int p = vcu; p < 256; p += G) att::combine_item(p >> 4, p & 15, PART, ML, Wkv_t, OMLA, (att::lptr)(ldsp + RING_OFF));
        if (BOTH(4)) GRID_BAR();
    }
    if (IN(5)) {
        PHASE_IDS();
        const att::lptr UH = (att::lptr)(ldsp + RING_OFF + att::M_UH); LAS float* WDW = (LAS float*)(ldsp + RING_OFF + att::M_WDW);
        __syncthreads();
        for (int i = tid; i < CW * CC / 4; i += NWAVES * 64) *(LAS f32x4*)(WDW + 4 * i) = *(const f32x4*)(w_dw + 4 * i);
        float bdw[8], gcn[8], bcn[8];
#pragma unroll
        for (int e = 0; e < 8; ++e) { bdw[e] = b_dw[8 * lane + e]; gcn[e] = g_cn[8 * lane + e]; bcn[e] = b_cn[8 * lane + e]; }
        for (int it = vcu; it < 512 + SBATCH; it += G) {
            __syncthreads();
            if (it < 512) { const int r0 = it * 32, b = r0 >> 11, s0 = r0 & (SEQ - 1);
                for (int i = tid; i < 62 * 64; i += NWAVES * 64) { const int lr = i >> 6, ch = i & 63, s = s0 - CST + lr;
                    v4u v = {0u, 0u, 0u, 0u}; if (s >= 0) v = *(const v4u*)(U + ((size_t)b * SEQ + s) * CC + ch * 8);
                    *(LAS v4u*)(UH + lr * 1024 + ch * 16) = v; }
                __syncthreads();
                att::mix_rows<4>(UH, WDW, wave * 4, (size_t)r0 + wave * 4, bdw, gcn, bcn, OMLA, MIX, lane);
            } else { const int bs = it - 512;
                for (int i = tid; i < 46 * 64; i += NWAVES * 64) { const int lr = i >> 6, ch = i & 63; v4u v;
                    if (lr < CST) { const float* sp = st_conv + ((size_t)bs * CST + lr) * CC + ch * 8; const f32x4 a = *(const f32x4*)sp, c = *(const f32x4*)(sp + 4);
                        v.x = pk2(a.x, a.y); v.y = pk2(a.z, a.w); v.z = pk2(c.x, c.y); v.w = pk2(c.z, c.w); }
                    else v = *(const v4u*)(U + ((size_t)TP + bs * SSEQ + (lr - CST)) * CC + ch * 8);
                    *(LAS v4u*)(UH + lr * 1024 + ch * 16) = v; }
                __syncthreads();
                att::mix_rows<2>(UH, WDW, wave * 2, (size_t)TP + bs * SSEQ + wave * 2, bdw, gcn, bcn, OMLA, MIX, lane);
            }
        }
        if (BOTH(5)) GRID_BAR();
    }
    if (IN(6)) {
        pg8::Gemm g{MIX, Wo_t, T, DM, DM}; pg8::StaticOrder S; S.init(T, DM, G, (int)blockIdx.x);
        pg8::EpiWo E{x_p, x_s, Y, HB, SSQ_H};
        pg8::gemm_phase<pg8::EpiWo, pg8::StaticOrder, true, true>(ldsp + RING_OFF, g, S, E);
        if (BOTH(6)) GRID_BAR();
    }
    if (IN(7)) {
        pg8::Gemm g{HB, Wgu_t, T, NGU, DM}; pg8::StaticOrder S; S.init(T, NGU, G, (int)blockIdx.x);
        pg8::EpiGU E{ACT, SSQ_H};
        pg8::gemm_phase<pg8::EpiGU, pg8::StaticOrder, true, true>(ldsp + RING_OFF, g, S, E);
        if (BOTH(7)) GRID_BAR();
    }
    if (IN(8)) {
        pg8::Gemm g{ACT, Wd_t, T, DM, DFF}; pg8::StaticOrder S; S.init(T, DM, G, (int)blockIdx.x);
        pg8::EpiDown E{Y};
        pg8::gemm_phase<pg8::EpiDown, pg8::StaticOrder, true, true>(ldsp + RING_OFF, g, S, E);
        if (BOTH(8)) GRID_BAR();
    }
    if (IN(9)) {
        PHASE_IDS();
        for (int m = gw; m < T; m += NGW) rms_row(Y + (size_t)m * DM, g_final, nullptr, Y + (size_t)m * DM, lane);
    }
#undef IN
#undef BOTH
}

extern "C" void kernel_launch(void* const* d_in, const int* in_sizes, int n_in, void* d_out, int out_size, void* d_ws, size_t ws_size, hipStream_t stream) {
    static int grid = 0;
    if (grid == 0) {
        if (n_in != 24 || in_sizes[0] != TP * DM || (size_t)out_size != O_END || ws_size < WS_END) { fprintf(stderr, "kernel_launch: shape mismatch (n_in %d, in0 %d, out %d, ws %zu); nothing launched\n", n_in, n_in > 0 ? in_sizes[0] : -1, out_size, ws_size); grid = -1; return; }
        int dev = 0, cus = 0, per_cu = 0;
        if (hipGetDevice(&dev) != hipSuccess || hipDeviceGetAttribute(&cus, hipDeviceAttributeMultiprocessorCount, dev) != hipSuccess) { fprintf(stderr, "kernel_launch: device query failed\n"); grid = -1; return; }
        if (hipFuncSetAttribute((const void*)mk_fwd, hipFuncAttributeMaxDynamicSharedMemorySize, LDS_BYTES) != hipSuccess) { fprintf(stderr, "kernel_launch: hipFuncSetAttribute failed\n"); grid = -1; return; }
        if (hipOccupancyMaxActiveBlocksPerMultiprocessor(&per_cu, (const void*)mk_fwd, NWAVES * 64, LDS_BYTES) != hipSuccess || per_cu < 1) { fprintf(stderr, "kernel_launch: occupancy query says %d workgroups per CU; nothing launched\n", per_cu); (void)hipGetLastError(); grid = -1; return; }
        grid = cus;
    }
    if (grid < 0) return;
    if (hipMemsetAsync((char*)d_ws + WS_CTL, 0, CTL_ZERO_BYTES, stream) != hipSuccess) { fprintf(stderr, "kernel_launch: hipMemsetAsync failed\n"); return; }
    Args a{};
    for (int i = 0; i < 24; ++i) a.in[i] = (const float*)d_in[i];
    a.out = (float*)d_out; a.ws = (unsigned char*)d_ws;
    for (int li = 0; li < N_LAUNCHES; ++li) {
        a.ph_lo = (N_LAUNCHES == NPHASE) ? li : 0; a.ph_hi = (N_LAUNCHES == NPHASE) ? li + 1 : NPHASE;
        hipLaunchKernelGGL(mk_fwd, dim3(grid), dim3(NWAVES * 64), LDS_BYTES, stream, a);
        const hipError_t le = hipPeekAtLastError();
        if (le != hipSuccess) { fprintf(stderr, "kernel_launch: launch %d failed: %s\n", li, hipGetErrorName(le)); break; }
    }
}
```

Baseline: 792.4 us.

## Split-K the sample row panel of Wo and down GEMMs, fuse residual into accumulator init

```diff
diff --git a/kernel.hip b/kernel.hip
--- a/kernel.hip
+++ b/kernel.hip
@@ -29,7 +29,7 @@
 __host__ __device__ __forceinline__ void stage_rc(int b, int& R, int& C) { const int st = b / 1024, sb = b % 1024, swz = sb ^ (((sb >> 9) & 1) << 5); R = (st >> 1) * 16 + swz / 64; C = (st & 1) * 32 + (swz % 64) / 2; }
 __host__ __device__ __forceinline__ int perm32(int rho) { const int n = rho >> 4, i = rho & 15; return 8 * (i >> 2) + 4 * n + (i & 3); }
 
-struct Unit { int pm, pn; };
+struct Unit { int pm, pn, kt0, nt, kind; };
 struct Gemm { const bf16_t* A; const bf16_t* Bt; int M, N, K; };
 
 struct StaticOrder {
@@ -39,7 +39,7 @@
         const long L = (long)i * G + c; if (L >= nwg) return false;
         int wgid = (int)L; { const int q = nwg / NXCD, r = nwg % NXCD, xcd = wgid % NXCD, off = wgid / NXCD; wgid = (xcd < r ? xcd * (q + 1) : r * (q + 1) + (xcd - r) * q) + off; }
         const int nig = WGM * nN, gid = wgid / nig, fm = gid * WGM, gsz = (nM - fm) < WGM ? (nM - fm) : WGM;
-        u.pm = fm + ((wgid % nig) % gsz); u.pn = (wgid % nig) / gsz; return true;
+        u.pm = fm + ((wgid % nig) % gsz); u.pn = (wgid % nig) / gsz; u.kt0 = 0; u.nt = 0; u.kind = 0; return true;
     }
     __device__ __forceinline__ void a_ready(const Unit&) const {}
     __device__ __forceinline__ void done(const Unit&) const {}
@@ -58,7 +58,7 @@
 }
 
 struct EpiBf16 {
-    static constexpr bool PERM = true, AFTER_DRAIN = false;
+    static constexpr bool PERM = true, AFTER_DRAIN = false, HAS_INIT = false;
     bf16_t* O; int ldc; int split_cols; size_t split_stride;
     __device__ __forceinline__ void operator()(const f32x4 (&acc)[2][2][4][2], const Unit& u, int wr, int wc, int fr, int fq) const {
         const int row0 = u.pm * BM + wr * 64 + fr; int colt = u.pn * BM; bf16_t* base = O;
@@ -74,7 +74,7 @@
 };
 
 struct EpiProj {
-    static constexpr bool PERM = true, AFTER_DRAIN = false;
+    static constexpr bool PERM = true, AFTER_DRAIN = false, HAS_INIT = false;
     bf16_t *CKVN, *CQ, *KPE, *U; float* out; float* ssq_q; const float* g_kv; const float* rope; PG8_LAS float* ex;
     __device__ __forceinline__ void operator()(const f32x4 (&acc)[2][2][4][2], const Unit& u, int wr, int wc, int fr, int fq) const {
         const bool smp = (u.pm == TP / BM);
@@ -137,14 +137,19 @@
 };
 
 struct EpiQ {
-    static constexpr bool PERM = true, AFTER_DRAIN = false;
+    static constexpr bool PERM = true, AFTER_DRAIN = false, HAS_INIT = false;
     bf16_t* Q; const float* ssq_q; const float* rope;
     __device__ __forceinline__ void operator()(const f32x4 (&acc)[2][2][4][2], const Unit& u, int wr, int wc, int fr, int fq) const {
+        float rr[2][4];
 #pragma unroll
         for (int ai = 0; ai < 2; ++ai)
 #pragma unroll
+            for (int m = 0; m < 4; ++m) rr[ai][m] = ssq_q[(size_t)u.pm * BM + ai * HALF + wr * 64 + m * 16 + fr];
+#pragma unroll
+        for (int ai = 0; ai < 2; ++ai)
+#pragma unroll
             for (int m = 0; m < 4; ++m) { const size_t row = (size_t)u.pm * BM + ai * HALF + wr * 64 + m * 16 + fr;
-                const float rq = rsqrtf(ssq_q[row] * (1.0f / QL) + EPS) * QSCALE; const float* tab = rope + (size_t)posidx((int)row) * 32;
+                const float rq = rsqrtf(rr[ai][m] * (1.0f / QL) + EPS) * QSCALE; const float* tab = rope + (size_t)posidx((int)row) * 32;
 #pragma unroll
                 for (int bj = 0; bj < 2; ++bj) { const int c0 = u.pn * BM + bj * HALF + wc * 32 + 8 * fq; const int gi = (c0 >> 3) % 12;
                     f32x4 v0 = acc[ai][bj][m][0] * rq, v1 = acc[ai][bj][m][1] * rq;
@@ -155,56 +160,136 @@
     }
 };
 
+struct PanelSplitOrder {
+    StaticOrder so; int nmini, mt;
+    __device__ __forceinline__ void init(int G_, int c_, int K, int mt_, bool minis = true) { so.init(TP, DM, G_, c_); mt = mt_; nmini = minis ? 4 * (K / BK / mt_) : 0; }
+    __device__ __forceinline__ bool next(int i, Unit& u) const {
+        const long L = (long)i * so.G + so.c;
+        if (L < so.nwg) return so.next(i, u);
+        const int m = (int)(L - so.nwg); if (m >= nmini) return false;
+        u.pm = TP / BM; u.pn = m & 3; u.kt0 = (m >> 2) * mt; u.nt = mt; u.kind = 1; return true;
+    }
+    __device__ __forceinline__ void a_ready(const Unit&) const {}
+    __device__ __forceinline__ void done(const Unit&) const {}
+};
+
 struct EpiWo {
-    static constexpr bool PERM = true, AFTER_DRAIN = false;
-    const float* xp; const float* xs; float* Y; bf16_t* HB; float* ssq_h;
+    static constexpr bool PERM = true, AFTER_DRAIN = false, HAS_INIT = true;
+    const float* xp; bf16_t* HB; float* ssq_h; float* SLAB; int mt; int probe;
+    __device__ __forceinline__ void init(f32x4 (&acc)[2][2][4][2], const Unit& u, int wr, int wc, int fr, int fq) const {
+        const int cb = u.pn * BM + wc * 32 + 8 * fq;
+        if (u.kind == 0) {
+#pragma unroll
+            for (int ai = 0; ai < 2; ++ai)
+#pragma unroll
+                for (int m = 0; m < 4; ++m) { const float* xr = xp + ((size_t)u.pm * BM + ai * HALF + wr * 64 + m * 16 + fr) * DM + cb;
+#pragma unroll
+                    for (int bj = 0; bj < 2; ++bj)
+#pragma unroll
+                        for (int n = 0; n < 2; ++n) acc[ai][bj][m][n] = *(const f32x4*)(xr + bj * HALF + 4 * n); }
+        } else {
+#pragma unroll
+            for (int ai = 0; ai < 2; ++ai)
+#pragma unroll
+                for (int m = 0; m < 4; ++m)
+#pragma unroll
+                    for (int bj = 0; bj < 2; ++bj)
+#pragma unroll
+                        for (int n = 0; n < 2; ++n) acc[ai][bj][m][n] = (f32x4){0.f, 0.f, 0.f, 0.f};
+        }
+    }
     __device__ __forceinline__ void operator()(const f32x4 (&acc)[2][2][4][2], const Unit& u, int wr, int wc, int fr, int fq) const {
-        const bool smp = (u.pm == TP / BM);
-#pragma unroll
-        for (int ai = 0; ai < 2; ++ai)
-#pragma unroll
-            for (int m = 0; m < 4; ++m) { const size_t row = (size_t)u.pm * BM + ai * HALF + wr * 64 + m * 16 + fr;
-                const float* xr = smp ? xs + (row - TP) * DM : xp + row * DM; float s = 0.f;
-#pragma unroll
-                for (int bj = 0; bj < 2; ++bj) { const int c0 = u.pn * BM + bj * HALF + wc * 32 + 8 * fq;
-                    const f32x4 h0 = *(const f32x4*)(xr + c0) + acc[ai][bj][m][0], h1 = *(const f32x4*)(xr + c0 + 4) + acc[ai][bj][m][1];
-                    *(f32x4*)(Y + row * DM + c0) = h0; *(f32x4*)(Y + row * DM + c0 + 4) = h1; *(u32x4*)(HB + row * DM + c0) = pack8(h0, h1);
-                    s += sq4(h0) + sq4(h1); }
-                s += __shfl_xor(s, 16); s += __shfl_xor(s, 32);
-                if (fq == 0) atomicAdd(ssq_h + row, s);
-                asm volatile("" ::: "memory"); }
+        const int cb = u.pn * BM + wc * 32 + 8 * fq;
+        if (probe == 2) {
+#pragma unroll
+            for (int ai = 0; ai < 2; ++ai)
+#pragma unroll
+                for (int bj = 0; bj < 2; ++bj)
+#pragma unroll
+                    for (int m = 0; m < 4; ++m) asm volatile("" :: "v"(acc[ai][bj][m][0]), "v"(acc[ai][bj][m][1]));
+            return; }
+        if (u.kind == 0) {
+#pragma unroll
+            for (int ai = 0; ai < 2; ++ai)
+#pragma unroll
+                for (int m = 0; m < 4; ++m) { const size_t row = (size_t)u.pm * BM + ai * HALF + wr * 64 + m * 16 + fr; float s = 0.f;
+#pragma unroll
+                    for (int bj = 0; bj < 2; ++bj) { *(u32x4*)(HB + row * DM + cb + bj * HALF) = pack8(acc[ai][bj][m][0], acc[ai][bj][m][1]); s += sq4(acc[ai][bj][m][0]) + sq4(acc[ai][bj][m][1]); }
+                    s += __shfl_xor(s, 16); s += __shfl_xor(s, 32);
+                    if (fq == 0) atomicAdd(ssq_h + row, s); }
+        } else { const int sl = u.kt0 / mt;
+#pragma unroll
+            for (int ai = 0; ai < 2; ++ai)
+#pragma unroll
+                for (int m = 0; m < 4; ++m) { const int rl = ai * HALF + wr * 64 + m * 16 + fr;
+#pragma unroll
+                    for (int bj = 0; bj < 2; ++bj) { float* sp = SLAB + ((size_t)sl * BM + rl) * DM + cb + bj * HALF; *(f32x4*)sp = acc[ai][bj][m][0]; *(f32x4*)(sp + 4) = acc[ai][bj][m][1]; } }
+        }
     }
 };
 
 struct EpiGU {
-    static constexpr bool PERM = true, AFTER_DRAIN = false;
+    static constexpr bool PERM = true, AFTER_DRAIN = false, HAS_INIT = false;
     bf16_t* ACT; const float* ssq_h;
     __device__ __forceinline__ void operator()(const f32x4 (&acc)[2][2][4][2], const Unit& u, int wr, int wc, int fr, int fq) const {
         const int c0 = u.pn * HALF + wc * 32 + 8 * fq;
+        float rr[2][4];
 #pragma unroll
         for (int ai = 0; ai < 2; ++ai)
 #pragma unroll
+            for (int m = 0; m < 4; ++m) rr[ai][m] = ssq_h[(size_t)u.pm * BM + ai * HALF + wr * 64 + m * 16 + fr];
+#pragma unroll
+        for (int ai = 0; ai < 2; ++ai)
+#pragma unroll
             for (int m = 0; m < 4; ++m) { const size_t row = (size_t)u.pm * BM + ai * HALF + wr * 64 + m * 16 + fr;
-                const float r = rsqrtf(ssq_h[row] * (1.0f / DM) + EPS);
+                const float r = rsqrtf(rr[ai][m] * (1.0f / DM) + EPS);
                 const f32x4 g0 = acc[ai][0][m][0] * r, g1 = acc[ai][0][m][1] * r, u0 = acc[ai][1][m][0] * r, u1 = acc[ai][1][m][1] * r;
-                *(u32x4*)(ACT + row * DFF + c0) = pack8(g0 * sigm4(g0) * u0, g1 * sigm4(g1) * u1);
-                asm volatile("" ::: "memory"); }
+                *(u32x4*)(ACT + row * DFF + c0) = pack8(g0 * sigm4(g0) * u0, g1 * sigm4(g1) * u1); }
     }
 };
 
 struct EpiDown {
-    static constexpr bool PERM = true, AFTER_DRAIN = false;
-    float* Y;
+    static constexpr bool PERM = true, AFTER_DRAIN = false, HAS_INIT = true;
+    bf16_t* H2; const bf16_t* HB; float* SLAB; int mt;
+    __device__ __forceinline__ void init(f32x4 (&acc)[2][2][4][2], const Unit& u, int wr, int wc, int fr, int fq) const {
+        const int cb = u.pn * BM + wc * 32 + 8 * fq;
+        if (u.kind == 0) {
+#pragma unroll
+            for (int ai = 0; ai < 2; ++ai)
+#pragma unroll
+                for (int m = 0; m < 4; ++m) { const bf16_t* p = HB + ((size_t)u.pm * BM + ai * HALF + wr * 64 + m * 16 + fr) * DM + cb;
+#pragma unroll
+                    for (int bj = 0; bj < 2; ++bj) { const u32x4 h = *(const u32x4*)(p + bj * HALF);
+                        acc[ai][bj][m][0] = (f32x4){__uint_as_float(h.x << 16), __uint_as_float(h.x & 0xffff0000u), __uint_as_float(h.y << 16), __uint_as_float(h.y & 0xffff0000u)};
+                        acc[ai][bj][m][1] = (f32x4){__uint_as_float(h.z << 16), __uint_as_float(h.z & 0xffff0000u), __uint_as_float(h.w << 16), __uint_as_float(h.w & 0xffff0000u)}; } }
+        } else {
+#pragma unroll
+            for (int ai = 0; ai < 2; ++ai)
+#pragma unroll
+                for (int m = 0; m < 4; ++m)
+#pragma unroll
+                    for (int bj = 0; bj < 2; ++bj)
+#pragma unroll
+                        for (int n = 0; n < 2; ++n) acc[ai][bj][m][n] = (f32x4){0.f, 0.f, 0.f, 0.f};
+        }
+    }
     __device__ __forceinline__ void operator()(const f32x4 (&acc)[2][2][4][2], const Unit& u, int wr, int wc, int fr, int fq) const {
-#pragma unroll
-        for (int ai = 0; ai < 2; ++ai)
-#pragma unroll
-            for (int m = 0; m < 4; ++m) { const size_t row = (size_t)u.pm * BM + ai * HALF + wr * 64 + m * 16 + fr;
-#pragma unroll
-                for (int bj = 0; bj < 2; ++bj) { float* p = Y + row * DM + u.pn * BM + bj * HALF + wc * 32 + 8 * fq;
-                    const f32x4 y0 = *(const f32x4*)p + acc[ai][bj][m][0], y1 = *(const f32x4*)(p + 4) + acc[ai][bj][m][1];
-                    *(f32x4*)p = y0; *(f32x4*)(p + 4) = y1; }
-                asm volatile("" ::: "memory"); }
+        const int sl = u.kt0 / mt; const int cb = u.pn * BM + wc * 32 + 8 * fq;
+        if (u.kind == 0) {
+#pragma unroll
+            for (int ai = 0; ai < 2; ++ai)
+#pragma unroll
+                for (int m = 0; m < 4; ++m) { bf16_t* p = H2 + ((size_t)u.pm * BM + ai * HALF + wr * 64 + m * 16 + fr) * DM + cb;
+#pragma unroll
+                    for (int bj = 0; bj < 2; ++bj) *(u32x4*)(p + bj * HALF) = pack8(acc[ai][bj][m][0], acc[ai][bj][m][1]); }
+        } else {
+#pragma unroll
+            for (int ai = 0; ai < 2; ++ai)
+#pragma unroll
+                for (int m = 0; m < 4; ++m) { const int rl = ai * HALF + wr * 64 + m * 16 + fr;
+#pragma unroll
+                    for (int bj = 0; bj < 2; ++bj) { float* p = SLAB + ((size_t)sl * BM + rl) * DM + cb + bj * HALF; *(f32x4*)p = acc[ai][bj][m][0]; *(f32x4*)(p + 4) = acc[ai][bj][m][1]; } }
+        }
     }
 };
 
@@ -238,16 +323,13 @@
     Unit cur, nxt; int ui = 0;
     if (!S.next(0, cur)) return;
     f32x4 acc[2][2][4][2];
-#pragma unroll
-    for (int a = 0; a < 2; ++a)
-#pragma unroll
-        for (int b = 0; b < 2; ++b)
-#pragma unroll
-            for (int m = 0; m < 4; ++m)
-#pragma unroll
-                for (int n = 0; n < 2; ++n) acc[a][b][m][n] = (f32x4){0.f, 0.f, 0.f, 0.f};
+#define PG8_ACC_INIT(u) do { if constexpr (Epi::HAS_INIT) { int t3 = tid; asm volatile("" : "+v"(t3)); E.init(acc, (u), wr, wc, t3 & 15, (t3 >> 4) & 3); } else { \
+        _Pragma("unroll") for (int a = 0; a < 2; ++a) _Pragma("unroll") for (int b = 0; b < 2; ++b) _Pragma("unroll") for (int m = 0; m < 4; ++m) _Pragma("unroll") for (int n = 0; n < 2; ++n) acc[a][b][m][n] = (f32x4){0.f, 0.f, 0.f, 0.f}; } } while (0)
+    PG8_ACC_INIT(cur);
     bf16x8 At[4][2], B0[2][2], B1[2][2];
-    const char* cA = (const char*)g.A + (size_t)cur.pm * tstep; const char* cB = (const char*)g.Bt + (size_t)cur.pn * tstep;
+#define PG8_UA(u) ((const char*)g.A + (size_t)(u).pm * tstep + (size_t)(u).kt0 * kstep)
+#define PG8_UB(u) ((const char*)g.Bt + (size_t)(u).pn * tstep + (size_t)(u).kt0 * kstep)
+    const char* cA = PG8_UA(cur); const char* cB = PG8_UB(cur);
     S.a_ready(cur);
     if constexpr (SP2) {
         PG8_STAGE(PG8_SB(0, 0), cB, voffB); PG8_STAGE(PG8_SB(0, 1), cB + hstep, voffB); PG8_STAGE(PG8_SA(0, 0), cA, voffA); PG8_STAGE(PG8_SA(0, 1), cA + hstep, voffA);
@@ -264,9 +346,10 @@
     }
     for (;;) {
         const bool has_next = S.next(ui + 1, nxt);
-        const char* nA = has_next ? (const char*)g.A + (size_t)nxt.pm * tstep : cA; const char* nB = has_next ? (const char*)g.Bt + (size_t)nxt.pn * tstep : cB;
-        for (int t = 0; t < nt; t += 2) {
-            const bool last = (t == nt - 2);
+        const char* nA = has_next ? PG8_UA(nxt) : cA; const char* nB = has_next ? PG8_UB(nxt) : cB;
+        const int unt = cur.nt ? cur.nt : nt;
+        for (int t = 0; t < unt; t += 2) {
+            const bool last = (t == unt - 2);
             const char* a1 = cA + (size_t)(t + 1) * kstep;
             const char* a2 = last ? nA : cA + (size_t)(t + 2) * kstep; const char* b2 = last ? nB : cB + (size_t)(t + 2) * kstep;
             const char* a3 = a2 + kstep; const char* b3 = b2 + kstep;
@@ -303,14 +386,7 @@
         if constexpr (!Epi::AFTER_DRAIN) { int t2 = tid; asm volatile("" : "+v"(t2)); const int fr2 = t2 & 15, fq2 = (t2 >> 4) & 3;
             E(acc, cur, wr, wc, fr2, fq2); S.done(cur); }
         if (!has_next) break;
-#pragma unroll
-        for (int a = 0; a < 2; ++a)
-#pragma unroll
-            for (int b = 0; b < 2; ++b)
-#pragma unroll
-                for (int m = 0; m < 4; ++m)
-#pragma unroll
-                    for (int n = 0; n < 2; ++n) acc[a][b][m][n] = (f32x4){0.f, 0.f, 0.f, 0.f};
+        PG8_ACC_INIT(nxt);
         cur = nxt; cA = nA; cB = nB; ++ui;
         if constexpr (ALIGN_EPI) { if (wr == 1) PG8_BAR; }
     }
@@ -318,6 +394,9 @@
     if constexpr (!ALIGN_EPI) { if (wr == 0) PG8_BAR; }
     PG8_BAR;
     if constexpr (Epi::AFTER_DRAIN) { E.fused(acc, cur, wr, wc, fr, fq, lds, wid, lane); S.done(cur); }
+#undef PG8_ACC_INIT
+#undef PG8_UA
+#undef PG8_UB
 #undef PG8_SA
 #undef PG8_SB
 #undef PG8_STAGE
@@ -579,7 +658,7 @@
     for (int r = 0; r < NR; ++r)
 #pragma unroll
         for (int e = 0; e < 8; ++e) acc[r][e] = bdw[e];
-#pragma unroll 1
+#pragma unroll 4
     for (int j = 0; j < CW; ++j) {
         const f32x4 w0 = *(const LAS f32x4*)(WDW + j * 512 + 8 * lane), w1 = *(const LAS f32x4*)(WDW + j * 512 + 8 * lane + 4);
 #pragma unroll
@@ -624,13 +703,19 @@
 #ifndef MK_N_LAUNCHES
 #define MK_N_LAUNCHES 1
 #endif
-constexpr int NPHASE = 10;
+constexpr int NPHASE = 11;
+#ifndef MK_DUP
+#define MK_DUP 0
+#endif
 constexpr int N_LAUNCHES = MK_N_LAUNCHES;
 
 constexpr size_t MiB = 1u << 20;
 constexpr size_t WS_CTL = 0, CTL_ZERO_BYTES = 512 * 1024;
 constexpr size_t WS_W1 = 1 * MiB, WS_WQ = 5 * MiB, WS_WKV = 6 * MiB, WS_WO = 7 * MiB, WS_WGU = 9 * MiB, WS_WD = 20 * MiB, WS_WUKN = 25 * MiB + 512 * 1024, WS_ROPE = 26 * MiB;
 constexpr size_t WS_XN = 27 * MiB, WS_MIX = WS_XN, WS_CQ = 60 * MiB, WS_CKVN = 73 * MiB, WS_KPE = 82 * MiB, WS_U = 84 * MiB, WS_Q = 101 * MiB, WS_ACT = 27 * MiB;
+constexpr size_t WS_H2 = 126 * MiB;
+constexpr size_t WS_SLAB6 = 208 * MiB, WS_SLAB8 = 212 * MiB;
+constexpr int MT6 = 4, MT8 = 4;
 constexpr size_t WS_KN = 126 * MiB, WS_V = 142 * MiB, WS_OMLA = 158 * MiB, WS_HB = 175 * MiB, WS_PART = 208 * MiB, WS_ML = 240 * MiB, WS_END = 241 * MiB;
 static_assert(WS_W1 + (size_t)N1 * DM * 2 <= WS_WQ && WS_WQ + (size_t)NQ * QL * 2 <= WS_WKV && WS_WKV + (size_t)NKV * KVL * 2 <= WS_WO && WS_WO + (size_t)DM * DM * 2 <= WS_WGU &&
               WS_WGU + (size_t)NGU * DM * 2 <= WS_WD && WS_WD + (size_t)DM * DFF * 2 <= WS_WUKN && WS_WUKN + (size_t)KVL * 512 * 2 <= WS_ROPE && WS_ROPE + (size_t)NPOS * 16 * 8 <= WS_XN, "weight map");
@@ -638,7 +723,7 @@
               WS_U + (size_t)T * CC * 2 <= WS_Q && WS_Q + (size_t)T * NQ * 2 <= WS_KN && WS_ACT + (size_t)T * DFF * 2 <= WS_KN && WS_KN + (size_t)TP * 512 * 2 <= WS_V &&
               WS_V + (size_t)TP * 512 * 2 <= WS_OMLA && WS_OMLA + (size_t)T * 512 * 2 <= WS_HB && WS_HB + (size_t)T * DM * 2 <= WS_PART && WS_PART + (size_t)256 * 128 * 256 * 4 <= WS_ML &&
               WS_ML + (size_t)256 * 128 * 2 * 4 <= WS_END, "activation map");
-constexpr int CW_TMO = 0, CW_CODE = 1, CW_BAR = 4096, CW_SSQ_Q = 16384, CW_SSQ_H = CW_SSQ_Q + T;
+constexpr int CW_TMO = 0, CW_CODE = 1, CW_BAR = 4096, CW_CNT6 = 8192, CW_SSQ_Q = 16384, CW_SSQ_H = CW_SSQ_Q + T;
 static_assert((size_t)(CW_SSQ_H + T) * 4 <= CTL_ZERO_BYTES, "CTL words inside the memset region");
 constexpr int RING_OFF = 0, RING_BYTES = 131072, EX_OFF = RING_BYTES, LDSCTL_OFF = EX_OFF + 4096, MISC_OFF = LDSCTL_OFF + 320, LDS_BYTES = 147456;
 static_assert(MISC_OFF + 128 <= LDS_BYTES && att::L_END <= RING_BYTES && att::D_END <= RING_BYTES && att::M_END <= RING_BYTES, "LDS map");
@@ -755,11 +840,22 @@
 struct SrcWd { static constexpr int N = DM; const float* w;
     __device__ __forceinline__ float load(int k, int n) const { return w[(size_t)k * DM + n]; } };
 
-__device__ __forceinline__ void rms_row(const float* xrow, const float* g, bf16* out_bf, float* out_f32, int lane) {
+__device__ __forceinline__ void rms_row(const float* xrow, const float* g, bf16* out_bf, float* out_f32, int lane, const float* slab = nullptr, int nslab = 0, const bf16* hbrow = nullptr) {
     const GAS f32x4* xr = (const GAS f32x4*)xrow + lane; const GAS f32x4* gr = (const GAS f32x4*)g + lane;
     f32x4 v[4]; float s = 0.f;
-#pragma unroll
-    for (int j = 0; j < 4; ++j) { v[j] = xr[64 * j]; s += (v[j].x * v[j].x + v[j].y * v[j].y) + (v[j].z * v[j].z + v[j].w * v[j].w); }
+    if (hbrow) {
+#pragma unroll
+        for (int j = 0; j < 4; ++j) { const unsigned long long h = ((const GAS unsigned long long*)hbrow + lane)[64 * j]; const unsigned lo = (unsigned)h, hi = (unsigned)(h >> 32);
+            v[j] = (f32x4){__uint_as_float(lo << 16), __uint_as_float(lo & 0xffff0000u), __uint_as_float(hi << 16), __uint_as_float(hi & 0xffff0000u)}; }
+    } else {
+#pragma unroll
+        for (int j = 0; j < 4; ++j) v[j] = xr[64 * j];
+    }
+    if (slab) for (int sl = 0; sl < nslab; ++sl) { const GAS f32x4* sr = (const GAS f32x4*)(slab + (size_t)sl * 256 * DM) + lane;
+#pragma unroll
+        for (int j = 0; j < 4; ++j) v[j] += sr[64 * j]; }
+#pragma unroll
+    for (int j = 0; j < 4; ++j) s += (v[j].x * v[j].x + v[j].y * v[j].y) + (v[j].z * v[j].z + v[j].w * v[j].w);
     const float r = rsqrtf(att::wave_sum(s) * (1.0f / DM) + EPS);
 #pragma unroll
     for (int j = 0; j < 4; ++j) { const f32x4 o = v[j] * r * gr[64 * j];
@@ -796,6 +892,7 @@
 #define BOTH(k) (IN(k) && IN((k) + 1))
     const int gw = vcu * NWAVES + wave, NGW = G * NWAVES, NGT = G * NWAVES * 64;
 
+    for (int rep_ = 0; rep_ < 1 + ((MK_DUP >> 0) & 1); ++rep_)
     if (IN(0)) {
         PHASE_IDS();
         LAS float* scr = (LAS float*)(ldsp + RING_OFF + wave * 16384);
@@ -818,13 +915,17 @@
         for (int i = gtid; i < SBATCH * (CST - SSEQ) * CC / 4; i += NGT) { const int c4 = i % (CC / 4), r = (i / (CC / 4)) % (CST - SSEQ), b = i / ((CC / 4) * (CST - SSEQ));
             *(f32x4*)(out + O_CVS + ((size_t)b * CST + r) * CC + c4 * 4) = *(const f32x4*)(st_conv + ((size_t)b * CST + SSEQ + r) * CC + c4 * 4); }
         if (BOTH(0)) GRID_BAR();
+        if ((MK_DUP >> 20) & 1) { GRID_BAR(); GRID_BAR(); GRID_BAR(); GRID_BAR(); }
     }
     if (IN(1)) {
         pg8::Gemm g{XN, W1t, T, N1, DM}; pg8::StaticOrder S; S.init(T, N1, G, (int)blockIdx.x);
+        if ((MK_DUP >> 1) & 1) { pg8::EpiProj Ed{CKVN, CQ, KPE, U, out, (float*)(ws + WS_ML), g_kv, ROPE, (LAS float*)(ldsp + EX_OFF)};
+            pg8::gemm_phase<pg8::EpiProj, pg8::StaticOrder, true, true>(ldsp + RING_OFF, g, S, Ed); GRID_BAR(); }
         pg8::EpiProj E{CKVN, CQ, KPE, U, out, SSQ_Q, g_kv, ROPE, (LAS float*)(ldsp + EX_OFF)};
         pg8::gemm_phase<pg8::EpiProj, pg8::StaticOrder, true, true>(ldsp + RING_OFF, g, S, E);
         if (BOTH(1)) GRID_BAR();
     }
+    for (int rep_ = 0; rep_ < 1 + ((MK_DUP >> 2) & 1); ++rep_)
     if (IN(2)) {
         { pg8::Gemm g{CQ, Wq_t, T, NQ, QL}; pg8::StaticOrder S; S.init(T, NQ, G, (int)blockIdx.x);
           pg8::EpiQ E{Q, SSQ_Q, ROPE};
@@ -834,6 +935,7 @@
           pg8::gemm_phase<pg8::EpiBf16, pg8::StaticOrder, true, true>(ldsp + RING_OFF, g, S, E); }
         if (BOTH(2)) GRID_BAR();
     }
+    for (int rep_ = 0; rep_ < 1 + ((MK_DUP >> 3) & 1); ++rep_)
     if (IN(3)) {
         PHASE_IDS();
         for (int p = vcu; p < 256; p += G) { const int bh = p >> 2, s = p & 3;
@@ -842,11 +944,13 @@
         for (int p = vcu; p < 256; p += G) att::decode_unit(p >> 4, p & 15, Q, WUKn, cache_kv, cache_kr, CKVN, KPE, PART, ML, (att::lptr)(ldsp + RING_OFF));
         if (BOTH(3)) GRID_BAR();
     }
+    for (int rep_ = 0; rep_ < 1 + ((MK_DUP >> 4) & 1); ++rep_)
     if (IN(4)) {
         PHASE_IDS();
         for (int p = vcu; p < 256; p += G) att::combine_item(p >> 4, p & 15, PART, ML, Wkv_t, OMLA, (att::lptr)(ldsp + RING_OFF));
         if (BOTH(4)) GRID_BAR();
     }
+    for (int rep_ = 0; rep_ < 1 + ((MK_DUP >> 5) & 1); ++rep_)
     if (IN(5)) {
         PHASE_IDS();
         const att::lptr UH = (att::lptr)(ldsp + RING_OFF + att::M_UH); LAS float* WDW = (LAS float*)(ldsp + RING_OFF + att::M_WDW);
@@ -858,17 +962,26 @@
         for (int it = vcu; it < 512 + SBATCH; it += G) {
             __syncthreads();
             if (it < 512) { const int r0 = it * 32, b = r0 >> 11, s0 = r0 & (SEQ - 1);
-                for (int i = tid; i < 62 * 64; i += NWAVES * 64) { const int lr = i >> 6, ch = i & 63, s = s0 - CST + lr;
-                    v4u v = {0u, 0u, 0u, 0u}; if (s >= 0) v = *(const v4u*)(U + ((size_t)b * SEQ + s) * CC + ch * 8);
-                    *(LAS v4u*)(UH + lr * 1024 + ch * 16) = v; }
+                v4u tmp[8];
+#pragma unroll
+                for (int k = 0; k < 8; ++k) { const int i = tid + 512 * k, lr = (i >> 6) < 61 ? (i >> 6) : 61, ch = i & 63, s = s0 - CST + lr;
+                    const v4u v = *(const v4u*)(U + ((size_t)b * SEQ + (s >= 0 ? s : 0)) * CC + ch * 8); tmp[k] = (s >= 0) ? v : (v4u){0u, 0u, 0u, 0u}; }
+#pragma unroll
+                for (int k = 0; k < 8; ++k) { const int i = tid + 512 * k; if (i < 62 * 64) *(LAS v4u*)(UH + (i >> 6) * 1024 + (i & 63) * 16) = tmp[k]; }
                 __syncthreads();
                 att::mix_rows<4>(UH, WDW, wave * 4, (size_t)r0 + wave * 4, bdw, gcn, bcn, OMLA, MIX, lane);
             } else { const int bs = it - 512;
-                for (int i = tid; i < 46 * 64; i += NWAVES * 64) { const int lr = i >> 6, ch = i & 63; v4u v;
-                    if (lr < CST) { const float* sp = st_conv + ((size_t)bs * CST + lr) * CC + ch * 8; const f32x4 a = *(const f32x4*)sp, c = *(const f32x4*)(sp + 4);
-                        v.x = pk2(a.x, a.y); v.y = pk2(a.z, a.w); v.z = pk2(c.x, c.y); v.w = pk2(c.z, c.w); }
-                    else v = *(const v4u*)(U + ((size_t)TP + bs * SSEQ + (lr - CST)) * CC + ch * 8);
-                    *(LAS v4u*)(UH + lr * 1024 + ch * 16) = v; }
+                f32x4 ta[4], tc[4]; v4u tu[2];
+#pragma unroll
+                for (int k = 0; k < 4; ++k) { const int i = tid + 512 * k, lr = (i >> 6) < CST - 1 ? (i >> 6) : CST - 1, ch = i & 63; const float* sp = st_conv + ((size_t)bs * CST + lr) * CC + ch * 8;
+                    ta[k] = *(const f32x4*)sp; tc[k] = *(const f32x4*)(sp + 4); }
+#pragma unroll
+                for (int k = 0; k < 2; ++k) { const int i = tid + 512 * k; tu[k] = *(const v4u*)(U + ((size_t)TP + bs * SSEQ + (i >> 6)) * CC + (i & 63) * 8); }
+#pragma unroll
+                for (int k = 0; k < 4; ++k) { const int i = tid + 512 * k; v4u v; v.x = pk2(ta[k].x, ta[k].y); v.y = pk2(ta[k].z, ta[k].w); v.z = pk2(tc[k].x, tc[k].y); v.w = pk2(tc[k].z, tc[k].w);
+                    if (i < CST * 64) *(LAS v4u*)(UH + (i >> 6) * 1024 + (i & 63) * 16) = v; }
+#pragma unroll
+                for (int k = 0; k < 2; ++k) { const int i = tid + 512 * k; *(LAS v4u*)(UH + (CST + (i >> 6)) * 1024 + (i & 63) * 16) = tu[k]; }
                 __syncthreads();
                 att::mix_rows<2>(UH, WDW, wave * 2, (size_t)TP + bs * SSEQ + wave * 2, bdw, gcn, bcn, OMLA, MIX, lane);
             }
@@ -876,26 +989,47 @@
         if (BOTH(5)) GRID_BAR();
     }
     if (IN(6)) {
-        pg8::Gemm g{MIX, Wo_t, T, DM, DM}; pg8::StaticOrder S; S.init(T, DM, G, (int)blockIdx.x);
-        pg8::EpiWo E{x_p, x_s, Y, HB, SSQ_H};
-        pg8::gemm_phase<pg8::EpiWo, pg8::StaticOrder, true, true>(ldsp + RING_OFF, g, S, E);
+        pg8::Gemm g{MIX, Wo_t, T, DM, DM}; pg8::PanelSplitOrder S; S.init(G, (int)blockIdx.x, DM, MT6);
+        if ((MK_DUP >> 6) & 1) { pg8::PanelSplitOrder Sd; Sd.init(G, (int)blockIdx.x, DM, MT6, ((MK_DUP >> 15) & 1) == 0); pg8::EpiWo Ed{x_p, HB, (float*)(ws + WS_ML), (float*)(ws + WS_SLAB6), MT6, (MK_DUP >> 12) & 7};
+            pg8::gemm_phase<pg8::EpiWo, pg8::PanelSplitOrder, true, true>(ldsp + RING_OFF, g, Sd, Ed); GRID_BAR(); }
+        pg8::EpiWo E{x_p, HB, SSQ_H, (float*)(ws + WS_SLAB6), MT6, 0};
+        pg8::gemm_phase<pg8::EpiWo, pg8::PanelSplitOrder, true, true>(ldsp + RING_OFF, g, S, E);
         if (BOTH(6)) GRID_BAR();
     }
     if (IN(7)) {
+        PHASE_IDS();
+        for (int r = gw; r < TS; r += NGW) { const GAS f32x4* xr = (const GAS f32x4*)(x_s + (size_t)r * DM) + lane; f32x4 v[4]; float s = 0.f;
+#pragma unroll
+            for (int j = 0; j < 4; ++j) v[j] = xr[64 * j];
+            for (int sl = 0; sl < DM / 64 / MT6; ++sl) { const GAS f32x4* sr = (const GAS f32x4*)((const float*)(ws + WS_SLAB6) + ((size_t)sl * 256 + r) * DM) + lane;
+#pragma unroll
+                for (int j = 0; j < 4; ++j) v[j] += sr[64 * j]; }
+            GAS unsigned long long* o8 = (GAS unsigned long long*)(HB + ((size_t)TP + r) * DM) + lane;
+#pragma unroll
+            for (int j = 0; j < 4; ++j) { s += (v[j].x * v[j].x + v[j].y * v[j].y) + (v[j].z * v[j].z + v[j].w * v[j].w); o8[64 * j] = (unsigned long long)pk2(v[j].x, v[j].y) | ((unsigned long long)pk2(v[j].z, v[j].w) << 32); }
+            s = att::wave_sum(s); if (lane == 0) SSQ_H[TP + r] = s; }
+        if (BOTH(7)) GRID_BAR();
+    }
+    for (int rep_ = 0; rep_ < 1 + ((MK_DUP >> 8) & 1); ++rep_)
+    if (IN(8)) {
         pg8::Gemm g{HB, Wgu_t, T, NGU, DM}; pg8::StaticOrder S; S.init(T, NGU, G, (int)blockIdx.x);
         pg8::EpiGU E{ACT, SSQ_H};
         pg8::gemm_phase<pg8::EpiGU, pg8::StaticOrder, true, true>(ldsp + RING_OFF, g, S, E);
-        if (BOTH(7)) GRID_BAR();
-    }
-    if (IN(8)) {
-        pg8::Gemm g{ACT, Wd_t, T, DM, DFF}; pg8::StaticOrder S; S.init(T, DM, G, (int)blockIdx.x);
-        pg8::EpiDown E{Y};
-        pg8::gemm_phase<pg8::EpiDown, pg8::StaticOrder, true, true>(ldsp + RING_OFF, g, S, E);
         if (BOTH(8)) GRID_BAR();
     }
     if (IN(9)) {
+        pg8::Gemm g{ACT, Wd_t, T, DM, DFF}; pg8::PanelSplitOrder S; S.init(G, (int)blockIdx.x, DFF, MT8);
+        if ((MK_DUP >> 9) & 1) { pg8::PanelSplitOrder Sd; Sd.init(G, (int)blockIdx.x, DFF, MT8, ((MK_DUP >> 15) & 1) == 0); pg8::EpiDown Ed{(bf16*)(ws + WS_H2), HB, (float*)(ws + WS_SLAB8), MT8};
+            pg8::gemm_phase<pg8::EpiDown, pg8::PanelSplitOrder, true, true>(ldsp + RING_OFF, g, Sd, Ed); GRID_BAR(); }
+        pg8::EpiDown E{(bf16*)(ws + WS_H2), HB, (float*)(ws + WS_SLAB8), MT8};
+        pg8::gemm_phase<pg8::EpiDown, pg8::PanelSplitOrder, true, true>(ldsp + RING_OFF, g, S, E);
+        if (BOTH(9)) GRID_BAR();
+    }
+    if (IN(10)) {
         PHASE_IDS();
-        for (int m = gw; m < T; m += NGW) rms_row(Y + (size_t)m * DM, g_final, nullptr, Y + (size_t)m * DM, lane);
+        bf16* H2 = (bf16*)(ws + WS_H2);
+        if ((MK_DUP >> 10) & 1) { for (int m = gw; m < T; m += NGW) rms_row(nullptr, g_final, nullptr, (float*)(ws + WS_XN) + (size_t)m * DM, lane, m >= TP ? (const float*)(ws + WS_SLAB8) + (size_t)(m - TP) * DM : nullptr, DFF / 64 / MT8, m >= TP ? HB + (size_t)m * DM : H2 + (size_t)m * DM); GRID_BAR(); }
+        for (int m = gw; m < T; m += NGW) rms_row(nullptr, g_final, nullptr, Y + (size_t)m * DM, lane, m >= TP ? (const float*)(ws + WS_SLAB8) + (size_t)(m - TP) * DM : nullptr, DFF / 64 / MT8, m >= TP ? HB + (size_t)m * DM : H2 + (size_t)m * DM);
     }
 #undef IN
 #undef BOTH
```

Result: faster. 724.8 us (-8.5%).
